# Optimization experiments

Hardware: AMD Instinct MI355X
Metric: run time of the kernel (lower is better)

Reference implementation:

```python
"""Hybrid bidirectional encoder trunk (2 layers) with parallel head groups.

Each layer: RMSNorm -> one combined input projection whose columns are split
between a multi-scale centred pooling mixer (4 channel groups, windows 2/4/8/16)
and a bidirectional order-2 Hyena long-convolution mixer -> concatenated
group outputs -> one output projection -> residual; then RMSNorm -> SwiGLU
FFN -> residual. 16 learned meta tokens are prepended before layer 1 and
dropped after the final RMSNorm.

Inputs:  x_prompt (BATCH, SEQ, D_MODEL), x_sample (DEC_BATCH, DEC_SEQ, D_MODEL),
         weights (leading DEPTH axis for per-layer arrays).
Outputs: (y_prompt (BATCH, SEQ, D_MODEL), y_sample (DEC_BATCH, DEC_SEQ, D_MODEL)).
"""
import math
import jax, jax.numpy as jnp
from jax import lax

D_MODEL = 2048
BATCH = 4
SEQ = 4096
DEPTH = 2
DEC_BATCH = 2
DEC_SEQ = 8192

N_META = 16
POOL_WIDTH = D_MODEL // 2
POOL_WINDOWS = (2, 4, 8, 16)
N_POOL_GROUPS = len(POOL_WINDOWS)
POOL_GROUP = POOL_WIDTH // N_POOL_GROUPS
HYENA_WIDTH = D_MODEL - POOL_WIDTH
HYENA_ORDER = 2
N_HYENA_PROJ = HYENA_ORDER + 1
SHORT_CONV = 3
FILTER_EMB = 33
FILTER_BANDS = (FILTER_EMB - 1) // 2
FILTER_WIDTH = 64
N_DIRS = 2
DECAY_TARGET = 1e-2
FAST_DECAY_PCT = 0.3
SLOW_DECAY_PCT = 1.5
IN_WIDTH = POOL_WIDTH + N_HYENA_PROJ * HYENA_WIDTH
FILTER_OUT = HYENA_ORDER * N_DIRS * HYENA_WIDTH
D_FF = -(-8 * D_MODEL // (3 * 256)) * 256
EPS = 1e-6


def rmsnorm(x, g):
    x32 = x.astype(jnp.float32)
    y = x32 * lax.rsqrt(jnp.mean(x32 * x32, axis=-1, keepdims=True) + EPS)
    return (y * g.astype(jnp.float32)).astype(x.dtype)


def pool_mixer(u, pool_w, pool_scale):
    B, L, C = u.shape
    u32 = u.astype(jnp.float32)
    cs = jnp.concatenate([jnp.zeros((B, 1, C), jnp.float32), jnp.cumsum(u32, axis=1)], axis=1)
    pos = jnp.arange(L)
    outs = []
    for g, w in enumerate(POOL_WINDOWS):
        lo = jnp.clip(pos - w // 2, 0, L)
        hi = jnp.clip(pos + w // 2, 0, L)
        csg = cs[..., g * POOL_GROUP:(g + 1) * POOL_GROUP]
        cnt = (hi - lo).astype(jnp.float32)[None, :, None]
        mean = (jnp.take(csg, hi, axis=1) - jnp.take(csg, lo, axis=1)) / cnt
        outs.append(mean - u32[..., g * POOL_GROUP:(g + 1) * POOL_GROUP])
    d = jnp.stack(outs, axis=2)
    y = jnp.einsum('blgc,gcd->blgd', d, pool_w.astype(jnp.float32)).reshape(B, L, C)
    return (y * pool_scale.astype(jnp.float32)).astype(u.dtype)


def short_conv(u, w, b):
    up = jnp.pad(u, ((0, 0), (1, 1), (0, 0)))
    return up[:, :-2] * w[0] + up[:, 1:-1] * w[1] + up[:, 2:] * w[2] + b


def hyena_filters(L, w1, b1, w2, b2, w3, b3, freq, w4):
    f32 = jnp.float32
    n = jnp.arange(L, dtype=f32)
    t = n / (L - 1)
    ang = (2.0 * math.pi / L) * n[:, None] * jnp.linspace(1e-4, FILTER_BANDS - 1, FILTER_BANDS, dtype=f32)[None, :]
    z = jnp.concatenate([t[:, None], jnp.cos(ang), -jnp.sin(ang)], axis=-1)
    fr = freq.astype(f32)
    h = jnp.sin(fr * (z @ w1.astype(f32) + b1.astype(f32)))
    h = jnp.sin(fr * (h @ w2.astype(f32) + b2.astype(f32)))
    h = jnp.sin(fr * (h @ w3.astype(f32) + b3.astype(f32)))
    k = (h @ w4.astype(f32)).reshape(L, HYENA_ORDER, N_DIRS, HYENA_WIDTH)
    deltas = jnp.linspace(math.log(DECAY_TARGET) / SLOW_DECAY_PCT,
                          math.log(DECAY_TARGET) / FAST_DECAY_PCT, HYENA_WIDTH, dtype=f32)
    decay = jnp.exp(-t[:, None] * jnp.abs(deltas)[None, :])
    return k * decay[:, None, None, :]


def long_conv(u, kf, kb, skip):
    B, L, C = u.shape
    u32 = u.astype(jnp.float32)
    kfull = jnp.concatenate([kf, jnp.zeros((1, C), jnp.float32), kb[:0:-1]], axis=0)
    U = jnp.fft.rfft(u32, n=2 * L, axis=1)
    K = jnp.fft.rfft(kfull, n=2 * L, axis=0)
    y = jnp.fft.irfft(U * K[None], n=2 * L, axis=1)[:, :L]
    return (y + u32 * skip.astype(jnp.float32)).astype(u.dtype)


def hyena_mixer(u, conv_w, conv_b, w1, b1, w2, b2, w3, b3, freq, w4, skip):
    L = u.shape[1]
    uc = short_conv(u, conv_w, conv_b)
    v, x1, x2 = jnp.split(uc, N_HYENA_PROJ, axis=-1)
    k = hyena_filters(L, w1, b1, w2, b2, w3, b3, freq, w4)
    z = x1 * long_conv(v, k[:, 0, 0], k[:, 0, 1], skip[0])
    return x2 * long_conv(z, k[:, 1, 0], k[:, 1, 1], skip[1])


def trunk(x, meta_tokens, norm1_g, in_proj, pool_w, pool_scale, hy_conv_w, hy_conv_b,
          flt_w1, flt_b1, flt_w2, flt_b2, flt_w3, flt_b3, flt_freq, flt_w4, hy_skip,
          out_proj, norm2_g, w_gate, w_up, w_down, final_g):
    B = x.shape[0]
    meta = jnp.broadcast_to(meta_tokens[None].astype(x.dtype), (B, N_META, D_MODEL))
    h = jnp.concatenate([meta, x], axis=1)
    for l in range(DEPTH):
        hn = rmsnorm(h, norm1_g[l])
        proj = hn @ in_proj[l]
        a = pool_mixer(proj[..., :POOL_WIDTH], pool_w[l], pool_scale[l])
        b = hyena_mixer(proj[..., POOL_WIDTH:], hy_conv_w[l], hy_conv_b[l],
                        flt_w1[l], flt_b1[l], flt_w2[l], flt_b2[l], flt_w3[l], flt_b3[l],
                        flt_freq[l], flt_w4[l], hy_skip[l])
        h = h + jnp.concatenate([a, b], axis=-1) @ out_proj[l]
        hn = rmsnorm(h, norm2_g[l])
        h = h + (jax.nn.silu(hn @ w_gate[l]) * (hn @ w_up[l])) @ w_down[l]
    return rmsnorm(h, final_g)[:, N_META:]


def setup_inputs(seed: int = 0) -> dict:
    key = jax.random.key(seed)
    ks = jax.random.split(key, 32)
    f32 = jnp.float32
    nrm = lambda k, shape, s: jax.random.normal(k, shape, f32) * s
    return {
        'x_prompt': nrm(ks[0], (BATCH, SEQ, D_MODEL), 1.0),
        'x_sample': nrm(ks[1], (DEC_BATCH, DEC_SEQ, D_MODEL), 1.0),
        'meta_tokens': nrm(ks[2], (N_META, D_MODEL), 1.0),
        'norm1_g': 1.0 + nrm(ks[3], (DEPTH, D_MODEL), 0.02),
        'in_proj': nrm(ks[4], (DEPTH, D_MODEL, IN_WIDTH), D_MODEL ** -0.5),
        'pool_w': nrm(ks[5], (DEPTH, N_POOL_GROUPS, POOL_GROUP, POOL_GROUP), POOL_GROUP ** -0.5),
        'pool_scale': 1.0 + nrm(ks[6], (DEPTH, POOL_WIDTH), 0.02),
        'hy_conv_w': nrm(ks[7], (DEPTH, SHORT_CONV, N_HYENA_PROJ * HYENA_WIDTH), SHORT_CONV ** -0.5),
        'hy_conv_b': nrm(ks[8], (DEPTH, N_HYENA_PROJ * HYENA_WIDTH), 0.02),
        'flt_w1': nrm(ks[9], (DEPTH, FILTER_EMB, FILTER_WIDTH), FILTER_EMB ** -0.5),
        'flt_b1': nrm(ks[10], (DEPTH, FILTER_WIDTH), 0.02),
        'flt_w2': nrm(ks[11], (DEPTH, FILTER_WIDTH, FILTER_WIDTH), FILTER_WIDTH ** -0.5),
        'flt_b2': nrm(ks[12], (DEPTH, FILTER_WIDTH), 0.02),
        'flt_w3': nrm(ks[13], (DEPTH, FILTER_WIDTH, FILTER_WIDTH), FILTER_WIDTH ** -0.5),
        'flt_b3': nrm(ks[14], (DEPTH, FILTER_WIDTH), 0.02),
        'flt_freq': 1.0 + nrm(ks[15], (DEPTH, FILTER_WIDTH), 0.02),
        'flt_w4': nrm(ks[16], (DEPTH, FILTER_WIDTH, FILTER_OUT), 0.05 * FILTER_WIDTH ** -0.5),
        'hy_skip': nrm(ks[17], (DEPTH, HYENA_ORDER, HYENA_WIDTH), 0.1),
        'out_proj': nrm(ks[18], (DEPTH, D_MODEL, D_MODEL), D_MODEL ** -0.5),
        'norm2_g': 1.0 + nrm(ks[19], (DEPTH, D_MODEL), 0.02),
        'w_gate': nrm(ks[20], (DEPTH, D_MODEL, D_FF), D_MODEL ** -0.5),
        'w_up': nrm(ks[21], (DEPTH, D_MODEL, D_FF), D_MODEL ** -0.5),
        'w_down': nrm(ks[22], (DEPTH, D_FF, D_MODEL), D_FF ** -0.5),
        'final_g': 1.0 + nrm(ks[23], (D_MODEL,), 0.02),
    }


def reference(x_prompt, x_sample, meta_tokens, norm1_g, in_proj, pool_w, pool_scale,
              hy_conv_w, hy_conv_b, flt_w1, flt_b1, flt_w2, flt_b2, flt_w3, flt_b3,
              flt_freq, flt_w4, hy_skip, out_proj, norm2_g, w_gate, w_up, w_down, final_g):
    y_prompt = trunk(x_prompt, meta_tokens, norm1_g, in_proj, pool_w, pool_scale, hy_conv_w, hy_conv_b,
                     flt_w1, flt_b1, flt_w2, flt_b2, flt_w3, flt_b3, flt_freq, flt_w4, hy_skip,
                     out_proj, norm2_g, w_gate, w_up, w_down, final_g)
    y_sample = trunk(x_sample, meta_tokens, norm1_g, in_proj, pool_w, pool_scale, hy_conv_w, hy_conv_b,
                     flt_w1, flt_b1, flt_w2, flt_b2, flt_w3, flt_b3, flt_freq, flt_w4, hy_skip,
                     out_proj, norm2_g, w_gate, w_up, w_down, final_g)
    return (y_prompt, y_sample)
```

## Files before the change

### kernel.hip

```cpp
#include <hip/hip_runtime.h>
#include <hip/hip_cooperative_groups.h>
#include <cstdio>
namespace cg = cooperative_groups;

#ifndef PHMASK
#define PHMASK 511
#endif
#ifndef SUB
#define SUB 7
#endif
#ifndef REPMASK
#define REPMASK 0
#endif
#ifndef MEGA
#define MEGA 1
#endif

#define LAS __attribute__((address_space(3)))
typedef unsigned short bf16_t;
typedef short bf16x8 __attribute__((ext_vector_type(8)));
typedef float f32x4 __attribute__((ext_vector_type(4)));
typedef float f32x16 __attribute__((ext_vector_type(16)));
typedef unsigned u32x4 __attribute__((ext_vector_type(4)));
typedef unsigned u32x2 __attribute__((ext_vector_type(2)));

constexpr int DM = 2048, TREAL = 32768, TTOK = 32864, TP = 33024, DFF = 5632;
constexpr int NTHREADS = 512;
constexpr int LDS_BYTES = 147456;
constexpr float EPSN = 1e-6f;

constexpr size_t WS_TAIL = 0;
constexpr size_t WS_XA   = WS_TAIL + (size_t)256 * DM * 4;
constexpr size_t WS_WIN  = WS_XA + (size_t)TP * DM * 2;
constexpr size_t WS_WOUT = WS_WIN + (size_t)4096 * DM * 2;
constexpr size_t WS_WGU  = WS_WOUT + (size_t)DM * DM * 2;
constexpr size_t WS_WDN  = WS_WGU + (size_t)2 * DFF * DM * 2;
constexpr size_t WS_H3   = WS_WDN + (size_t)DM * DFF * 2;
constexpr size_t WS_W4T  = WS_H3 + (size_t)(8208 + 4112) * 64 * 4;
constexpr size_t WS_BIG  = WS_W4T + (size_t)4096 * 64 * 4;
constexpr size_t WS_P    = WS_BIG;
constexpr size_t WS_UT   = WS_P + (size_t)TP * 1024 * 2;
constexpr size_t WS_GFS  = WS_UT + (size_t)3072 * TP * 2;
constexpr size_t WS_GFP  = WS_GFS + (size_t)2048 * 16416 * 2;
constexpr size_t WS_HID  = WS_BIG;
constexpr size_t WS_END  = WS_BIG + (size_t)TP * DFF * 2;
static_assert(WS_GFP + (size_t)2048 * 8224 * 2 <= WS_END, "big region");

struct Params {
    const float* in[24];
    float* out;
    unsigned char* ws;
};
typedef const __attribute__((address_space(4))) unsigned long long* kseg_t;
struct DP {
    kseg_t ks; int tid, bid, nb;
    __device__ __forceinline__ const float* in_(int k) const { return (const float*)ks[k]; }
    __device__ __forceinline__ float* out_() const { return (float*)ks[24]; }
    __device__ __forceinline__ unsigned char* ws_() const { return (unsigned char*)ks[25]; }
};

__device__ __forceinline__ unsigned cvt_pk_bf16(float lo, float hi) { unsigned r; asm volatile("v_cvt_pk_bf16_f32 %0, %1, %2" : "=v"(r) : "v"(lo), "v"(hi)); return r; }
__device__ __forceinline__ bf16_t f2bf(float f) { return (bf16_t)(cvt_pk_bf16(f, 0.f) & 0xffffu); }
__device__ __forceinline__ float bf2f(unsigned v) { return __uint_as_float(v << 16); }
__device__ __forceinline__ float bflo(unsigned w) { return __uint_as_float(w << 16); }
__device__ __forceinline__ float bfhi(unsigned w) { return __uint_as_float(w & 0xffff0000u); }
__device__ __forceinline__ float wave_sum(float v) {
#pragma unroll
    for (int o = 32; o >= 1; o >>= 1) v += __shfl_xor(v, o);
    return v;
}
__device__ __forceinline__ int seq_rbase(int sq) { return sq < 4 ? sq * 4096 : 16384 + (sq - 4) * 8192; }
__device__ __forceinline__ int seq_row(int sq, int p) { return p < 16 ? TREAL + 16 * sq + p : seq_rbase(sq) + p - 16; }

namespace pg8 {
constexpr int BM = 256, BK = 64, HALF = 128, HTB = HALF * BK * 2, STAGE_BYTES = 8 * HTB, NXCD = 8, WGM = 8;
__device__ __forceinline__ int lds_byte(int r, int c) { const int st = (r >> 4) * 2 + (c >> 5), rr = r & 15, cc = c & 31, ob = rr * 64 + cc * 2; return st * 1024 + (ob ^ (((ob >> 9) & 1) << 5)); }
__device__ __forceinline__ void stage_rc(int b, int& R, int& C) { const int st = b / 1024, sb = b % 1024, swz = sb ^ (((sb >> 9) & 1) << 5); R = (st >> 1) * 16 + swz / 64; C = (st & 1) * 32 + (swz % 64) / 2; }
__device__ __forceinline__ int perm32(int rho) { const int n = rho >> 4, i = rho & 15; return 8 * (i >> 2) + 4 * n + (i & 3); }

struct Unit { const char* a; const char* b; int pm, pn, prob; };
struct Prob { const bf16_t* A; const bf16_t* Bt; int nM, nN; };
struct Sched2 {
    const bf16_t* A0; const bf16_t* B0; const bf16_t* A1; const bf16_t* B1; int nM0, nN0, nM1, nN1, nwg0, nwg1; int K, G, c;
    __device__ __forceinline__ void init(const Prob& p0, const Prob& p1, int K_, int G_, int c_) { A0 = p0.A; B0 = p0.Bt; A1 = p1.A; B1 = p1.Bt; nM0 = p0.nM; nN0 = p0.nN; nM1 = p1.nM; nN1 = p1.nN;
        nwg0 = nM0 * nN0; nwg1 = nM1 * nN1; K = K_; G = G_; c = c_; }
    __device__ __forceinline__ bool next(int i, Unit& u) const {
        long L = (long)i * G + c; int q = 0;
        if (L >= nwg0) { L -= nwg0; q = 1; if (L >= nwg1) return false; }
        const int nM = q ? nM1 : nM0, nN = q ? nN1 : nN0, nw = q ? nwg1 : nwg0;
        int wgid = (int)L; { const int qq = nw / NXCD, r = nw % NXCD, xcd = wgid % NXCD, off = wgid / NXCD; wgid = (xcd < r ? xcd * (qq + 1) : r * (qq + 1) + (xcd - r) * qq) + off; }
        const int nig = WGM * nN, gid = wgid / nig, fm = gid * WGM, gsz = (nM - fm) < WGM ? (nM - fm) : WGM;
        u.pm = fm + ((wgid % nig) % gsz); u.pn = (wgid % nig) / gsz; u.prob = q;
        const size_t tstep = (size_t)BM * K * 2;
        u.a = (const char*)(q ? A1 : A0) + (size_t)u.pm * tstep; u.b = (const char*)(q ? B1 : B0) + (size_t)u.pn * tstep;
        return true;
    }
};

struct EpiStore {
    static constexpr bool PERM = true;
    bf16_t* O[2]; int ldc[2];
    __device__ __forceinline__ void operator()(const f32x4 (&acc)[2][2][4][2], const Unit& u, int wr, int wc, int fr, int fq) const {
        bf16_t* base = u.prob ? O[1] : O[0]; const int ld = u.prob ? ldc[1] : ldc[0];
        const int row0 = u.pm * BM + wr * 64 + fr, col0 = u.pn * BM + wc * 32 + 8 * fq;
#pragma unroll
        for (int ai = 0; ai < 2; ++ai)
#pragma unroll
            for (int m = 0; m < 4; ++m) { bf16_t* rowp = base + (size_t)(row0 + ai * HALF + m * 16) * ld + col0;
#pragma unroll
                for (int bj = 0; bj < 2; ++bj) { const f32x4 v0 = acc[ai][bj][m][0], v1 = acc[ai][bj][m][1];
                    u32x4 w; w.x = cvt_pk_bf16(v0[0], v0[1]); w.y = cvt_pk_bf16(v0[2], v0[3]); w.z = cvt_pk_bf16(v1[0], v1[1]); w.w = cvt_pk_bf16(v1[2], v1[3]);
                    *(u32x4*)(rowp + bj * HALF) = w; } }
    }
};
struct EpiResid {
    static constexpr bool PERM = false;
    float* hmain; float* htail;
    __device__ __forceinline__ void operator()(const f32x4 (&acc)[2][2][4][2], const Unit& u, int wr, int wc, int fr, int fq) const {
        float* base = (u.pm < TREAL / BM) ? hmain + (size_t)u.pm * BM * DM : htail;
        const int row0 = wr * 64 + fr, col0 = u.pn * BM + wc * 32 + 4 * fq;
#pragma unroll
        for (int ai = 0; ai < 2; ++ai)
#pragma unroll
            for (int m = 0; m < 4; ++m) { float* rowp = base + (size_t)(row0 + ai * HALF + m * 16) * DM + col0;
#pragma unroll
                for (int bj = 0; bj < 2; ++bj)
#pragma unroll
                    for (int n = 0; n < 2; ++n) { f32x4* p = (f32x4*)(rowp + bj * HALF + n * 16); *p = *p + acc[ai][bj][m][n]; } }
    }
};
struct EpiSwiGLU {
    static constexpr bool PERM = true;
    bf16_t* O;
    __device__ __forceinline__ void operator()(const f32x4 (&acc)[2][2][4][2], const Unit& u, int wr, int wc, int fr, int fq) const {
        const int row0 = u.pm * BM + wr * 64 + fr, col0 = u.pn * HALF + wc * 32 + 8 * fq;
#pragma unroll
        for (int ai = 0; ai < 2; ++ai)
#pragma unroll
            for (int m = 0; m < 4; ++m) { bf16_t* rowp = O + (size_t)(row0 + ai * HALF + m * 16) * DFF + col0;
                float r[8];
#pragma unroll
                for (int n = 0; n < 2; ++n)
#pragma unroll
                    for (int e = 0; e < 4; ++e) { const float g = acc[ai][0][m][n][e], up = acc[ai][1][m][n][e];
                        r[n * 4 + e] = g * __builtin_amdgcn_rcpf(1.0f + __expf(-g)) * up; }
                u32x4 w; w.x = cvt_pk_bf16(r[0], r[1]); w.y = cvt_pk_bf16(r[2], r[3]); w.z = cvt_pk_bf16(r[4], r[5]); w.w = cvt_pk_bf16(r[6], r[7]);
                *(u32x4*)rowp = w; }
    }
};

template <class Epi, class Sched>
__device__ __forceinline__ void gemm_phase(const DP& p, LAS unsigned char* lds, const Sched& S, const Epi& E) {
    const int tid = p.tid, wid = __builtin_amdgcn_readfirstlane(tid >> 6), lane = tid & 63, wr = wid >> 2, wc = wid & 3, fr = lane & 15, fq = lane >> 4;
    const int K = S.K, nt = K / BK;
    unsigned voffA[2], voffB[2];
#pragma unroll
    for (int i = 0; i < 2; ++i) { int R, C; stage_rc(tid * 16 + i * 8192, R, C); const int Rb = Epi::PERM ? ((R & ~31) + perm32(R & 31)) : R;
        voffA[i] = (unsigned)(R * K + C) * 2u; voffB[i] = (unsigned)(Rb * K + C) * 2u; }
    const size_t kstep = (size_t)(BK * 2);
    const size_t hstep = (size_t)HALF * K * 2;
    const unsigned ldsw = (unsigned)wid * 1024u;
    const int aoff = lds_byte(wr * 64 + fr, fq * 8), boff = lds_byte(wc * 32 + fr, fq * 8);
#define PG8_SA(b, h) (((b) * 2 + (h)) * HTB)
#define PG8_SB(b, h) ((4 + (b) * 2 + (h)) * HTB)
#define PG8_STAGE(bufoff, gbase, voff) do { _Pragma("unroll") for (int _i = 0; _i < 2; ++_i) \
        __builtin_amdgcn_global_load_lds((const unsigned*)((const char*)(gbase) + (voff)[_i]), (LAS unsigned*)(lds + (bufoff) + ldsw + _i * 8192), 16, 0, 0); } while (0)
#define PG8_LDA(dst, b, h) do { _Pragma("unroll") for (int m = 0; m < 4; ++m) _Pragma("unroll") for (int k = 0; k < 2; ++k) dst[m][k] = *(const LAS bf16x8*)(lds + PG8_SA(b, h) + aoff + m * 2048 + k * 1024); } while (0)
#define PG8_LDB(dst, b, h) do { _Pragma("unroll") for (int n = 0; n < 2; ++n) _Pragma("unroll") for (int k = 0; k < 2; ++k) dst[n][k] = *(const LAS bf16x8*)(lds + PG8_SB(b, h) + boff + n * 2048 + k * 1024); } while (0)
#define PG8_MMA(ai, bj, At, Bt) do { __builtin_amdgcn_s_setprio(1); _Pragma("unroll") for (int m = 0; m < 4; ++m) _Pragma("unroll") for (int n = 0; n < 2; ++n) _Pragma("unroll") for (int k = 0; k < 2; ++k) \
        acc[ai][bj][m][n] = __builtin_amdgcn_mfma_f32_16x16x32_bf16(Bt[n][k], At[m][k], acc[ai][bj][m][n], 0, 0, 0); __builtin_amdgcn_s_setprio(0); } while (0)
#define PG8_WAIT_V(n) asm volatile("s_waitcnt vmcnt(" #n ")" ::: "memory")
#define PG8_WAIT_L(n) asm volatile("s_waitcnt lgkmcnt(" #n ")" ::: "memory")
#define PG8_BAR __builtin_amdgcn_s_barrier()
#define PG8_SCHED __builtin_amdgcn_sched_barrier(0)
    Unit cur, nxt; int ui = 0;
    if (!S.next(0, cur)) return;
    f32x4 acc[2][2][4][2];
#pragma unroll
    for (int a = 0; a < 2; ++a)
#pragma unroll
        for (int b = 0; b < 2; ++b)
#pragma unroll
            for (int m = 0; m < 4; ++m)
#pragma unroll
                for (int n = 0; n < 2; ++n) acc[a][b][m][n] = (f32x4){0.f, 0.f, 0.f, 0.f};
    bf16x8 At[4][2], B0[2][2], B1[2][2];
    const char* cA = cur.a; const char* cB = cur.b;
    PG8_STAGE(PG8_SB(0, 0), cB, voffB); PG8_STAGE(PG8_SA(0, 0), cA, voffA); PG8_STAGE(PG8_SB(0, 1), cB + hstep, voffB); PG8_STAGE(PG8_SA(0, 1), cA + hstep, voffA);
    if (wr == 1) PG8_BAR;
    PG8_WAIT_V(4); PG8_BAR;
    PG8_STAGE(PG8_SB(1, 0), cB + kstep, voffB); PG8_STAGE(PG8_SA(1, 0), cA + kstep, voffA); PG8_STAGE(PG8_SB(1, 1), cB + hstep + kstep, voffB);
    PG8_WAIT_V(6); PG8_BAR;
    for (;;) {
        const bool has_next = S.next(ui + 1, nxt);
        const char* nA = has_next ? nxt.a : cA; const char* nB = has_next ? nxt.b : cB;
        for (int t = 0; t < nt; t += 2) {
            const bool last = (t == nt - 2);
            const char* a1 = cA + (size_t)(t + 1) * kstep;
            const char* a2 = last ? nA : cA + (size_t)(t + 2) * kstep; const char* b2 = last ? nB : cB + (size_t)(t + 2) * kstep;
            const char* a3 = a2 + kstep; const char* b3 = b2 + kstep;
            PG8_LDB(B0, 0, 0); PG8_SCHED; PG8_LDA(At, 0, 0); PG8_STAGE(PG8_SA(1, 1), a1 + hstep, voffA);
            PG8_WAIT_L(8); PG8_BAR; PG8_WAIT_L(0); PG8_MMA(0, 0, At, B0); PG8_BAR; PG8_SCHED;
            PG8_LDB(B1, 0, 1); PG8_STAGE(PG8_SB(0, 0), b2, voffB);
            PG8_BAR; PG8_WAIT_L(0); PG8_MMA(0, 1, At, B1); PG8_BAR;
            PG8_LDA(At, 0, 1); PG8_STAGE(PG8_SA(0, 0), a2, voffA);
            PG8_BAR; PG8_WAIT_L(0); PG8_MMA(1, 0, At, B0); PG8_BAR; PG8_SCHED;
            PG8_STAGE(PG8_SB(0, 1), b2 + hstep, voffB);
            PG8_WAIT_V(6); PG8_BAR; PG8_MMA(1, 1, At, B1); PG8_BAR;
            PG8_LDB(B0, 1, 0); PG8_SCHED; PG8_LDA(At, 1, 0); PG8_STAGE(PG8_SA(0, 1), a2 + hstep, voffA);
            PG8_WAIT_L(8); PG8_BAR; PG8_WAIT_L(0); PG8_MMA(0, 0, At, B0); PG8_BAR; PG8_SCHED;
            PG8_LDB(B1, 1, 1); PG8_STAGE(PG8_SB(1, 0), b3, voffB);
            PG8_BAR; PG8_WAIT_L(0); PG8_MMA(0, 1, At, B1); PG8_BAR;
            PG8_LDA(At, 1, 1); PG8_STAGE(PG8_SA(1, 0), a3, voffA);
            PG8_BAR; PG8_WAIT_L(0); PG8_MMA(1, 0, At, B0); PG8_BAR; PG8_SCHED;
            PG8_STAGE(PG8_SB(1, 1), b3 + hstep, voffB);
            PG8_WAIT_V(6); PG8_BAR; PG8_MMA(1, 1, At, B1); PG8_BAR;
        }
        E(acc, cur, wr, wc, fr, fq);
        if (!has_next) break;
#pragma unroll
        for (int a = 0; a < 2; ++a)
#pragma unroll
            for (int b = 0; b < 2; ++b)
#pragma unroll
                for (int m = 0; m < 4; ++m)
#pragma unroll
                    for (int n = 0; n < 2; ++n) acc[a][b][m][n] = (f32x4){0.f, 0.f, 0.f, 0.f};
        cur = nxt; cA = nA; cB = nB; ++ui;
    }
    PG8_WAIT_V(0);
    if (wr == 0) PG8_BAR;
    PG8_BAR;
#undef PG8_SA
#undef PG8_SB
#undef PG8_STAGE
#undef PG8_LDA
#undef PG8_LDB
#undef PG8_MMA
#undef PG8_WAIT_V
#undef PG8_WAIT_L
#undef PG8_BAR
#undef PG8_SCHED
}
}

__device__ __forceinline__ void norm_rows(const DP& p, int mode, const float* gain) {
    const int lane = p.tid & 63, gw = p.bid * 8 + (p.tid >> 6), nw = p.nb * 8;
    float* tail = (float*)(p.ws_() + WS_TAIL); bf16_t* hn = (bf16_t*)(p.ws_() + WS_XA);
    const int nrows = (mode == 2) ? TREAL : TP;
    f32x4 g[8];
#pragma unroll
    for (int j = 0; j < 8; ++j) g[j] = *(const f32x4*)(gain + 4 * (lane + 64 * j));
    for (int r = gw; r < nrows; r += nw) {
        if (r >= TTOK) {
#pragma unroll
            for (int j = 0; j < 8; ++j) { *(u32x2*)(hn + (size_t)r * DM + 4 * (lane + 64 * j)) = (u32x2){0u, 0u};
                if (mode == 0) *(f32x4*)(tail + (size_t)(r - TREAL) * DM + 4 * (lane + 64 * j)) = (f32x4){0.f, 0.f, 0.f, 0.f}; }
            continue;
        }
        float* hrow = (r < TREAL) ? p.out_() + (size_t)r * DM : tail + (size_t)(r - TREAL) * DM;
        const float* src = hrow;
        if (mode == 0) src = (r < 16384) ? p.in_(0) + (size_t)r * DM : (r < TREAL) ? p.in_(1) + (size_t)(r - 16384) * DM : p.in_(2) + (size_t)((r - TREAL) & 15) * DM;
        f32x4 v[8]; float ss = 0.f;
#pragma unroll
        for (int j = 0; j < 8; ++j) { v[j] = *(const f32x4*)(src + 4 * (lane + 64 * j)); ss += v[j][0] * v[j][0] + v[j][1] * v[j][1] + v[j][2] * v[j][2] + v[j][3] * v[j][3]; }
        ss = wave_sum(ss);
        const float rstd = 1.0f / sqrtf(ss * (1.0f / DM) + EPSN);
#pragma unroll
        for (int j = 0; j < 8; ++j) {
            const f32x4 o = v[j] * rstd * g[j];
            if (mode == 0) *(f32x4*)(hrow + 4 * (lane + 64 * j)) = v[j];
            if (mode == 2) *(f32x4*)(hrow + 4 * (lane + 64 * j)) = o;
            else { u32x2 w; w.x = cvt_pk_bf16(o[0], o[1]); w.y = cvt_pk_bf16(o[2], o[3]); *(u32x2*)(hn + (size_t)r * DM + 4 * (lane + 64 * j)) = w; }
        }
    }
}

__device__ __forceinline__ void transpose_cvt(const DP& p, LAS unsigned char* lds, const float* src, int K, int N, bf16_t* dst, int ldd, int koff, int mode) {
    LAS float* tile = (LAS float*)lds;
    const int tid = p.tid, nkt = K / 64, nnt = N / 64;
    for (int t = p.bid; t < nkt * nnt; t += p.nb) {
        const int k0 = (t / nnt) * 64, n0 = (t % nnt) * 64;
#pragma unroll
        for (int it = 0; it < 2; ++it) { const int e = tid + it * 512, kk = e >> 4, n4 = e & 15;
            const f32x4 v = *(const f32x4*)(src + (size_t)(k0 + kk) * N + n0 + 4 * n4);
            tile[kk * 65 + 4 * n4 + 0] = v[0]; tile[kk * 65 + 4 * n4 + 1] = v[1]; tile[kk * 65 + 4 * n4 + 2] = v[2]; tile[kk * 65 + 4 * n4 + 3] = v[3]; }
        __syncthreads();
        { const int nn = tid >> 3, k8 = tid & 7; float f[8];
#pragma unroll
          for (int j = 0; j < 8; ++j) f[j] = tile[(8 * k8 + j) * 65 + nn];
          const int n = n0 + nn; const int drow = (mode == 0) ? n : ((n >> 7) * 256 + (n & 127) + (mode == 2 ? 128 : 0));
          u32x4 w; w.x = cvt_pk_bf16(f[0], f[1]); w.y = cvt_pk_bf16(f[2], f[3]); w.z = cvt_pk_bf16(f[4], f[5]); w.w = cvt_pk_bf16(f[6], f[7]);
          *(u32x4*)(dst + (size_t)drow * ldd + koff + k0 + 8 * k8) = w; }
        __syncthreads();
    }
}
__device__ __forceinline__ void fold_pool(const DP& p, const float* pw, const float* sc, const float* wo, bf16_t* dst) {
    const int tid = p.tid;
    for (int it = p.bid; it < 512; it += p.nb) {
        const int g = it >> 7, c8 = (it >> 2) & 31, n = (it & 3) * 512 + tid;
        float acc[8];
#pragma unroll
        for (int e = 0; e < 8; ++e) acc[e] = 0.f;
        const float* pwr = pw + (size_t)(g * 256 + c8 * 8) * 256;
        for (int d = 0; d < 256; ++d) {
            const float wv = wo[(size_t)(g * 256 + d) * DM + n] * sc[g * 256 + d];
#pragma unroll
            for (int e = 0; e < 8; ++e) acc[e] += pwr[e * 256 + d] * wv;
        }
        u32x4 w; w.x = cvt_pk_bf16(acc[0], acc[1]); w.y = cvt_pk_bf16(acc[2], acc[3]); w.z = cvt_pk_bf16(acc[4], acc[5]); w.w = cvt_pk_bf16(acc[6], acc[7]);
        *(u32x4*)(dst + (size_t)n * DM + g * 256 + c8 * 8) = w;
    }
}
__device__ __forceinline__ void prep_weights(const DP& p, LAS unsigned char* lds, int l) {
    transpose_cvt(p, lds, p.in_(4) + (size_t)l * DM * 4096, DM, 4096, (bf16_t*)(p.ws_() + WS_WIN), DM, 0, 0);
    transpose_cvt(p, lds, p.in_(18) + (size_t)l * DM * DM + (size_t)1024 * DM, 1024, DM, (bf16_t*)(p.ws_() + WS_WOUT), DM, 1024, 0);
    transpose_cvt(p, lds, p.in_(20) + (size_t)l * DM * DFF, DM, DFF, (bf16_t*)(p.ws_() + WS_WGU), DM, 0, 1);
    transpose_cvt(p, lds, p.in_(21) + (size_t)l * DM * DFF, DM, DFF, (bf16_t*)(p.ws_() + WS_WGU), DM, 0, 2);
    transpose_cvt(p, lds, p.in_(22) + (size_t)l * DFF * DM, DFF, DM, (bf16_t*)(p.ws_() + WS_WDN), DFF, 0, 0);
    fold_pool(p, p.in_(5) + (size_t)l * 4 * 256 * 256, p.in_(6) + (size_t)l * 1024, p.in_(18) + (size_t)l * DM * DM, (bf16_t*)(p.ws_() + WS_WOUT));
    { const float* w4 = p.in_(16) + (size_t)l * 64 * 4096; float* w4t = (float*)(p.ws_() + WS_W4T);
      for (int i = p.bid * NTHREADS + p.tid; i < 4096 * 64; i += p.nb * NTHREADS) w4t[i] = w4[(size_t)(i & 63) * 4096 + (i >> 6)]; }
}

__device__ __forceinline__ void mlp_layer(LAS float* hl, int lane, int nin, const float* w, const float* b, const float* fr) {
    float acc[64];
#pragma unroll
    for (int j = 0; j < 64; ++j) acc[j] = b[j];
#pragma unroll 1
    for (int i = 0; i < nin; ++i) {
        const float hv = hl[i * 64 + lane];
#pragma unroll
        for (int j = 0; j < 64; ++j) acc[j] += hv * w[i * 64 + j];
    }
#pragma unroll
    for (int j = 0; j < 64; ++j) hl[j * 64 + lane] = __sinf(fr[j] * acc[j]);
}
__device__ __forceinline__ void filter_h3(const DP& p, LAS unsigned char* lds, int l) {
    const int lane = p.tid & 63, wv = __builtin_amdgcn_readfirstlane(p.tid >> 6), gw = __builtin_amdgcn_readfirstlane(p.bid * 8 + (p.tid >> 6)), nw = p.nb * 8;
    const float* w1 = p.in_(9) + (size_t)l * 33 * 64; const float* b1 = p.in_(10) + l * 64;
    const float* w2 = p.in_(11) + (size_t)l * 64 * 64; const float* b2 = p.in_(12) + l * 64;
    const float* w3 = p.in_(13) + (size_t)l * 64 * 64; const float* b3 = p.in_(14) + l * 64;
    const float* fr = p.in_(15) + l * 64;
    float* h3 = (float*)(p.ws_() + WS_H3);
    LAS float* hl = (LAS float*)lds + wv * 4096;
    for (int item = gw; item < 129 + 65; item += nw) {
        const int tr = item < 129 ? 1 : 0, tile = tr ? item : item - 129, L = tr ? 8208 : 4112;
        const int n = tile * 64 + lane; const bool valid = n < L;
        const float nf = (float)n, t = nf / (float)(L - 1);
        hl[lane] = t;
#pragma unroll
        for (int b = 0; b < 16; ++b) { const float band = 1e-4f + (float)b * ((15.0f - 1e-4f) / 15.0f);
            const float ang = (6.283185307179586f / (float)L) * nf * band; hl[(1 + b) * 64 + lane] = __cosf(ang); hl[(17 + b) * 64 + lane] = -__sinf(ang); }
        mlp_layer(hl, lane, 33, w1, b1, fr);
        mlp_layer(hl, lane, 64, w2, b2, fr);
        mlp_layer(hl, lane, 64, w3, b3, fr);
        if (valid) { float* o = h3 + (size_t)((tr ? 0 : 8208) + n) * 64;
#pragma unroll
            for (int j = 0; j < 16; ++j) *(f32x4*)(o + 4 * j) = (f32x4){hl[(4 * j) * 64 + lane], hl[(4 * j + 1) * 64 + lane], hl[(4 * j + 2) * 64 + lane], hl[(4 * j + 3) * 64 + lane]}; }
    }
}
__device__ __forceinline__ bf16x8 cvt8(const f32x4 a, const f32x4 b) { u32x4 o; o.x = cvt_pk_bf16(a[0], a[1]); o.y = cvt_pk_bf16(a[2], a[3]); o.z = cvt_pk_bf16(b[0], b[1]); o.w = cvt_pk_bf16(b[2], b[3]); return __builtin_bit_cast(bf16x8, o); }
__device__ __forceinline__ void filter_gen(const DP& p, LAS unsigned char* lds, int l) {
    const int lane = p.tid & 63, wv = __builtin_amdgcn_readfirstlane(p.tid >> 6), gw = __builtin_amdgcn_readfirstlane(p.bid * 8 + (p.tid >> 6)), nw = p.nb * 8;
    const float* w4t = (const float*)(p.ws_() + WS_W4T); const float* h3 = (const float*)(p.ws_() + WS_H3);
    const float* skip = p.in_(17) + (size_t)l * 2 * 1024;
    LAS bf16_t* S = (LAS bf16_t*)(lds + wv * 8448);
    const int col = lane & 31, hh = lane >> 5;
    constexpr int NS = 2 * 65 * 8, NPI = 2 * 33 * 8;
    for (int item = gw; item < NS + NPI; item += nw) {
        const int tr = item < NS ? 1 : 0, it2 = tr ? item : item - NS;
        const int L = tr ? 8208 : 4112, GL = 2 * L;
        const int part = it2 & 7, bd = it2 >> 3, dir = bd & 1, b = bd >> 1, o = part >> 2, ct0 = (part & 3) * 8;
        const int nbase = 128 * b + dir;
        const float invL1 = 1.0f / (float)(L - 1);
        bf16x8 A[4][4];
#pragma unroll
        for (int r = 0; r < 4; ++r) {
            int n = nbase + 32 * r + col; n = n < L ? n : L - 1;
            const float* hr = h3 + (size_t)((tr ? 0 : 8208) + n) * 64 + 8 * hh;
#pragma unroll
            for (int s4 = 0; s4 < 4; ++s4) A[r][s4] = cvt8(*(const f32x4*)(hr + 16 * s4), *(const f32x4*)(hr + 16 * s4 + 4));
        }
        bf16_t* gbase = (bf16_t*)(p.ws_() + (tr ? WS_GFS : WS_GFP)) + (size_t)o * 1024 * GL;
        const int ebase = dir ? L + 128 * b : L - 128 * b - 128;
#pragma unroll 1
        for (int ct = 0; ct < 8; ++ct) {
            const int c = (ct0 + ct) * 32 + col;
            const float* wr = w4t + (size_t)(o * 2048 + dir * 1024 + c) * 64 + 8 * hh;
            bf16x8 Bf[4];
#pragma unroll
            for (int s4 = 0; s4 < 4; ++s4) Bf[s4] = cvt8(*(const f32x4*)(wr + 16 * s4), *(const f32x4*)(wr + 16 * s4 + 4));
            const float d0 = -3.0701134573253946f, d1 = -15.350567286626973f;
            const float kc = -fabsf(d0 + (float)c * ((d1 - d0) / 1023.0f)) * 1.4426950408889634f;
            const float sk = skip[o * 1024 + c];
#pragma unroll
            for (int r = 0; r < 4; ++r) {
                f32x16 acc;
#pragma unroll
                for (int i = 0; i < 16; ++i) acc[i] = 0.f;
#pragma unroll
                for (int s4 = 0; s4 < 4; ++s4) acc = __builtin_amdgcn_mfma_f32_32x32x16_bf16(A[r][s4], Bf[s4], acc, 0, 0, 0);
#pragma unroll
                for (int q = 0; q < 4; ++q) {
                    const int nl0 = 32 * r + 8 * q + 4 * hh;
                    float v[4];
#pragma unroll
                    for (int e = 0; e < 4; ++e) { const int n = nbase + nl0 + e; const float t = (float)n * invL1;
                        float x = acc[4 * q + e] * __builtin_amdgcn_exp2f(t * kc);
                        if (dir == 0 && n == 0) x += sk;
                        v[e] = n < L ? x : 0.f; }
                    u32x2 w;
                    if (dir) { w.x = cvt_pk_bf16(v[0], v[1]); w.y = cvt_pk_bf16(v[2], v[3]); *(LAS u32x2*)(S + col * 132 + nl0) = w; }
                    else     { w.x = cvt_pk_bf16(v[3], v[2]); w.y = cvt_pk_bf16(v[1], v[0]); *(LAS u32x2*)(S + col * 132 + 124 - nl0) = w; }
                }
            }
#pragma unroll
            for (int u = 0; u < 8; ++u) {
                const int id = u * 64 + lane, colr = id >> 4, k = id & 15;
                const u32x2 lo = *(const LAS u32x2*)(S + colr * 132 + 8 * k), hi = *(const LAS u32x2*)(S + colr * 132 + 8 * k + 4);
                const int e0 = ebase + 8 * k;
                if (e0 >= 0 && e0 + 8 <= GL) *(u32x4*)(gbase + (size_t)((ct0 + ct) * 32 + colr) * GL + e0) = (u32x4){lo.x, lo.y, hi.x, hi.y};
            }
        }
    }
}

__device__ __forceinline__ void pool_acc(float (&s)[8], const u32x4 v, float sg) {
    s[0] += sg * bflo(v.x); s[1] += sg * bfhi(v.x); s[2] += sg * bflo(v.y); s[3] += sg * bfhi(v.y); s[4] += sg * bflo(v.z); s[5] += sg * bfhi(v.z); s[6] += sg * bflo(v.w); s[7] += sg * bfhi(v.w);
}
__device__ __forceinline__ void pool_window(const DP& p) {
    const bf16_t* P = (const bf16_t*)(p.ws_() + WS_P); bf16_t* mix = (bf16_t*)(p.ws_() + WS_XA);
    const int total = (4 * 257 + 2 * 513) * 128;
    for (int idx = p.bid * NTHREADS + p.tid; idx < total; idx += p.nb * NTHREADS) {
        const int run = idx >> 7, c8 = idx & 127;
        int sq, r, L;
        if (run < 4 * 257) { sq = run / 257; r = run - sq * 257; L = 4112; } else { const int r2 = run - 4 * 257; sq = 4 + r2 / 513; r = r2 - (sq - 4) * 513; L = 8208; }
        const int hw = 1 << (c8 >> 5), p0 = 16 * r;
        const bf16_t* Pc = P + 8 * c8;
        float s[8];
#pragma unroll
        for (int e = 0; e < 8; ++e) s[e] = 0.f;
        { const int lo = p0 - hw < 0 ? 0 : p0 - hw, hi = p0 + hw > L ? L : p0 + hw;
          for (int q = lo; q < hi; ++q) pool_acc(s, *(const u32x4*)(Pc + (size_t)seq_row(sq, q) * 1024), 1.0f); }
#pragma unroll 4
        for (int i = 0; i < 16; ++i) {
            const int pp = p0 + i;
            const int lo = pp - hw < 0 ? 0 : pp - hw, hi = pp + hw > L ? L : pp + hw;
            const float inv = 1.0f / (float)(hi - lo);
            const int row = seq_row(sq, pp);
            const u32x4 v = *(const u32x4*)(Pc + (size_t)row * 1024);
            u32x4 w;
            w.x = cvt_pk_bf16(s[0] * inv - bflo(v.x), s[1] * inv - bfhi(v.x)); w.y = cvt_pk_bf16(s[2] * inv - bflo(v.y), s[3] * inv - bfhi(v.y));
            w.z = cvt_pk_bf16(s[4] * inv - bflo(v.z), s[5] * inv - bfhi(v.z)); w.w = cvt_pk_bf16(s[6] * inv - bflo(v.w), s[7] * inv - bfhi(v.w));
            *(u32x4*)(mix + (size_t)row * DM + 8 * c8) = w;
            if (pp + hw < L) pool_acc(s, *(const u32x4*)(Pc + (size_t)seq_row(sq, pp + hw) * 1024), 1.0f);
            if (pp - hw >= 0) pool_acc(s, *(const u32x4*)(Pc + (size_t)seq_row(sq, pp - hw) * 1024), -1.0f);
        }
    }
}

constexpr int HYH_U = 0, HYH_FB = 35840, HYH_ZB = HYH_FB + 33280, HYH_RED = HYH_ZB + 512, HYH_SIZE = HYH_RED + 1024;
static_assert(2 * HYH_SIZE <= LDS_BYTES, "hyena LDS");
constexpr int FPAD = 176;
template <int TR> struct HG;
template <> struct HG<1> { static constexpr int L = 8208, B = 2, NSB = 16, BSE = 8720, NIN = 513, SQ0 = 4; };
template <> struct HG<0> { static constexpr int L = 4112, B = 4, NSB = 8,  BSE = 4416, NIN = 257, SQ0 = 0; };
__device__ __forceinline__ int uphys(int q) { return q + 8 * (q >> 7); }

struct ARaw { u32x2 w01, w23, w45; };
__device__ __forceinline__ ARaw hy_raw_a(const LAS unsigned char* p8) { ARaw r; r.w01 = *(const LAS u32x2*)p8; r.w23 = *(const LAS u32x2*)(p8 + 8); r.w45 = *(const LAS u32x2*)(p8 + 16); return r; }
__device__ __forceinline__ bf16x8 hy_fin_a(const ARaw& r, bool dsel, unsigned bsh) {
    const unsigned s0 = dsel ? r.w01.y : r.w01.x, s1 = dsel ? r.w23.x : r.w01.y, s2 = dsel ? r.w23.y : r.w23.x, s3 = dsel ? r.w45.x : r.w23.y, s4 = dsel ? r.w45.y : r.w45.x;
    u32x4 o; o.x = __builtin_amdgcn_alignbit(s1, s0, bsh); o.y = __builtin_amdgcn_alignbit(s2, s1, bsh); o.z = __builtin_amdgcn_alignbit(s3, s2, bsh); o.w = __builtin_amdgcn_alignbit(s4, s3, bsh);
    return __builtin_bit_cast(bf16x8, o);
}
template <int TR>
__device__ __forceinline__ void hy_conv(LAS unsigned char* hl, int wq, int lane, f32x16 (&acc)[4]) {
    typedef HG<TR> G;
    const LAS unsigned char* Ub = hl + HYH_U; const LAS unsigned char* FBb = hl + HYH_FB;
    const int n = lane & 31, h = lane >> 5;
    const int sbi = n % G::NSB, beta = n / G::NSB, sb0 = wq * G::NSB;
    const int abase = FPAD + (G::L - 1) - n + 8 * h;
    const int ab2 = 2 * abase, ab8 = ab2 & ~7; const bool dsel = (ab2 & 4) != 0; const unsigned bsh = (ab2 & 2) ? 16u : 0u;
    constexpr int KS = (G::L - 16) / 16 + 8 * (G::NSB - 1) + 1, NIT = (KS + 1) / 2, NOUT = (NIT + 3) / 4;
    const int dlo = 128 * sb0 - (G::L - 16);
    constexpr int MMAX = (G::L - 16) / 128;
#pragma unroll
    for (int r = 0; r < 4; ++r)
#pragma unroll
        for (int i = 0; i < 16; ++i) acc[r][i] = 0.f;
    bf16x8 qe[4], qo[4];
#pragma unroll
    for (int r = 0; r < 4; ++r) { qe[r] = hy_fin_a(hy_raw_a(FBb + (ab8 - 2 * (dlo + 32 * r))), dsel, bsh); qo[r] = hy_fin_a(hy_raw_a(FBb + (ab8 - 2 * (dlo + 16 + 32 * r))), dsel, bsh); }
    const int ub2 = 2 * (beta * G::BSE + 8 * h);
    int M = sbi + MMAX;
    const LAS unsigned char* zb = hl + HYH_ZB + 256;
#define HY_PB(MM, first) ({ const bool v_ = (first) ? ((unsigned)(MM) <= (unsigned)MMAX) : ((unsigned)((MM) - 1) < (unsigned)MMAX); v_ ? (Ub + ub2 + 272 * (MM)) : zb; })
    const LAS unsigned char* pb0 = HY_PB(M, true); const LAS unsigned char* pb1 = HY_PB(M, false);
    bf16x8 be = *(const LAS bf16x8*)pb0, bo = *(const LAS bf16x8*)(pb1 - 2 * (16 + 8));
    const LAS unsigned char* pa = FBb + (ab8 - 2 * (dlo + 128));
#pragma unroll 1
    for (int I = 0; I < NOUT; ++I) {
        const LAS unsigned char* pn0 = HY_PB(M - 1, true); const LAS unsigned char* pn1 = HY_PB(M - 1, false);
#pragma unroll
        for (int j = 0; j < 4; ++j) {
            const ARaw ra = hy_raw_a(pa - 2 * (32 * j)), rb = hy_raw_a(pa - 2 * (32 * j + 16));
            bf16x8 nbe, nbo;
            if (j < 3) { nbe = *(const LAS bf16x8*)(pb1 - 2 * (32 * (j + 1) + 8)); nbo = *(const LAS bf16x8*)(pb1 - 2 * (32 * (j + 1) + 16 + 8)); }
            else       { nbe = *(const LAS bf16x8*)pn0;                            nbo = *(const LAS bf16x8*)(pn1 - 2 * (16 + 8)); }
#pragma unroll
            for (int r = 0; r < 4; ++r) acc[r] = __builtin_amdgcn_mfma_f32_32x32x16_bf16(qe[(j + r) & 3], be, acc[r], 0, 0, 0);
#pragma unroll
            for (int r = 0; r < 4; ++r) acc[r] = __builtin_amdgcn_mfma_f32_32x32x16_bf16(qo[(j + r) & 3], bo, acc[r], 0, 0, 0);
            qe[j] = hy_fin_a(ra, dsel, bsh); qo[j] = hy_fin_a(rb, dsel, bsh);
            be = nbe; bo = nbo;
        }
        pa -= 256; pb0 = pn0; pb1 = pn1; --M;
    }
#undef HY_PB
    {
        f32x16 at;
#pragma unroll
        for (int i = 0; i < 16; ++i) at[i] = 0.f;
        constexpr int MS = (G::NIN + 3) / 4;
        const int m0 = wq * MS, m1 = (m0 + MS < G::NIN) ? m0 + MS : G::NIN;
        const bool colv = n < G::B;
        const int ut2 = 2 * ((colv ? n : 0) * G::BSE + 8 * h);
#pragma unroll 2
        for (int m = m0; m < m1; ++m) {
            const int d = (G::L - 16) - 16 * m;
            const bf16x8 a = hy_fin_a(hy_raw_a(FBb + (ab8 - 2 * d)), dsel, bsh);
            const bf16x8 b = *(const LAS bf16x8*)(colv ? Ub + ut2 + 2 * (16 * m + 8 * ((16 * m) >> 7)) : zb);
            at = __builtin_amdgcn_mfma_f32_32x32x16_bf16(a, b, at, 0, 0, 0);
        }
        LAS float* RED = (LAS float*)(hl + HYH_RED);
        if (colv) {
#pragma unroll
            for (int i = 0; i < 8; ++i) { const int arow = (i & 3) + 8 * (i >> 2) + 4 * h; RED[(wq * 16 + arow) * 4 + n] = at[i]; }
        }
    }
}
template <int TR>
__device__ __forceinline__ void hy_load_stream(const DP& p, LAS unsigned char* hl, int lt, int l, int k, int c, bool toU) {
    typedef HG<TR> G;
    const int ch = k * 1024 + c;
    const float* cw = p.in_(7) + (size_t)l * 3 * 3072; const float* cb = p.in_(8) + (size_t)l * 3072;
    const float w0 = cw[ch], w1 = cw[3072 + ch], w2 = cw[2 * 3072 + ch], bb = cb[ch];
    const bf16_t* src = (const bf16_t*)(p.ws_() + WS_UT) + (size_t)ch * TP;
    LAS bf16_t* U = (LAS bf16_t*)(hl + HYH_U); LAS bf16_t* X = (LAS bf16_t*)(hl + HYH_FB);
    constexpr int nch = G::L / 8;
    for (int idx = lt; idx < G::B * nch; idx += 256) {
        const int b = idx / nch, q = idx - b * nch, p0 = 8 * q, sq = G::SQ0 + b;
        const int moff = TREAL + 16 * sq, roff = seq_rbase(sq);
        const int off = p0 < 16 ? moff + p0 : roff + p0 - 16;
        const u32x4 v = *(const u32x4*)(src + off);
        float x[10];
        x[0] = (p0 == 0) ? 0.f : bf2f(p0 == 16 ? src[moff + 15] : src[off - 1]);
        x[9] = (p0 + 8 >= G::L) ? 0.f : bf2f(p0 + 8 == 16 ? src[roff] : src[off + 8]);
        x[1] = bflo(v.x); x[2] = bfhi(v.x); x[3] = bflo(v.y); x[4] = bfhi(v.y); x[5] = bflo(v.z); x[6] = bfhi(v.z); x[7] = bflo(v.w); x[8] = bfhi(v.w);
        float y[8];
#pragma unroll
        for (int j = 0; j < 8; ++j) y[j] = w0 * x[j] + w1 * x[j + 1] + w2 * x[j + 2] + bb;
        u32x4 w; w.x = cvt_pk_bf16(y[0], y[1]); w.y = cvt_pk_bf16(y[2], y[3]); w.z = cvt_pk_bf16(y[4], y[5]); w.w = cvt_pk_bf16(y[6], y[7]);
        LAS bf16_t* dst = toU ? U + b * G::BSE + uphys(p0) : X + b * G::L + p0;
        *(LAS u32x4*)dst = w;
    }
}
template <int TR>
__device__ __forceinline__ void hy_load_filter(const DP& p, LAS unsigned char* hl, int lt, int o, int c) {
    typedef HG<TR> G;
    constexpr int GL = 2 * G::L;
    const bf16_t* gf = (const bf16_t*)(p.ws_() + (TR ? WS_GFS : WS_GFP)) + ((size_t)o * 1024 + c) * GL;
    LAS bf16_t* FB = (LAS bf16_t*)(hl + HYH_FB);
    if (lt < FPAD / 8) *(LAS u32x4*)(FB + 8 * lt) = (u32x4){0u, 0u, 0u, 0u};
    for (int idx = lt; idx < GL / 8; idx += 256) *(LAS u32x4*)(FB + FPAD + 8 * idx) = *(const u32x4*)(gf + 8 * idx);
}
template <int TR>
__device__ __forceinline__ void hy_items(const DP& p, LAS unsigned char* lds, int l, int vcu) {
    typedef HG<TR> G;
    const int tid = p.tid, lane = tid & 63, wave = __builtin_amdgcn_readfirstlane(tid >> 6), hf = wave >> 2, wq = wave & 3, lt = tid & 255;
    LAS unsigned char* hl = lds + hf * HYH_SIZE;
    LAS bf16_t* U = (LAS bf16_t*)(hl + HYH_U); const LAS bf16_t* X = (const LAS bf16_t*)(hl + HYH_FB); const LAS float* RED = (const LAS float*)(hl + HYH_RED);
    bf16_t* UT = (bf16_t*)(p.ws_() + WS_UT);
    const int n = lane & 31, hh = lane >> 5, sbi = n % G::NSB, beta = n / G::NSB, sb = wq * G::NSB + sbi;
    for (int pit = vcu; pit < 512; pit += p.nb) {
        const int c = 2 * pit + hf;
        if (lt < 32) *(LAS u32x4*)(hl + HYH_ZB + 16 * lt) = (u32x4){0u, 0u, 0u, 0u};
        hy_load_stream<TR>(p, hl, lt, l, 0, c, true);
        hy_load_filter<TR>(p, hl, lt, 0, c);
        __syncthreads();
        f32x16 acc[4];
        hy_conv<TR>(hl, wq, lane, acc);
        __syncthreads();
        hy_load_stream<TR>(p, hl, lt, l, 1, c, false);
        __syncthreads();
#pragma unroll
        for (int r = 0; r < 4; ++r)
#pragma unroll
            for (int qd = 0; qd < 4; ++qd) {
                const int t0 = 128 * sb + 32 * r + 8 * qd + 4 * hh;
                const u32x2 xv = *(const LAS u32x2*)(X + beta * G::L + t0);
                u32x2 w; w.x = cvt_pk_bf16(bflo(xv.x) * acc[r][4 * qd], bfhi(xv.x) * acc[r][4 * qd + 1]); w.y = cvt_pk_bf16(bflo(xv.y) * acc[r][4 * qd + 2], bfhi(xv.y) * acc[r][4 * qd + 3]);
                *(LAS u32x2*)(U + beta * G::BSE + uphys(t0)) = w;
            }
        if (lt < 16 * G::B) { const int a = lt & 15, b = lt >> 4; float y = 0.f;
#pragma unroll
            for (int w = 0; w < 4; ++w) y += RED[(w * 16 + a) * 4 + b];
            const int t = (G::L - 16) + a;
            U[b * G::BSE + uphys(t)] = f2bf(bf2f(X[b * G::L + t]) * y); }
        __syncthreads();
        hy_load_filter<TR>(p, hl, lt, 1, c);
        __syncthreads();
        hy_conv<TR>(hl, wq, lane, acc);
        __syncthreads();
        hy_load_stream<TR>(p, hl, lt, l, 2, c, false);
        __syncthreads();
        bf16_t* orow = UT + (size_t)c * TP;
#pragma unroll
        for (int r = 0; r < 4; ++r)
#pragma unroll
            for (int qd = 0; qd < 4; ++qd) {
                const int t0 = 128 * sb + 32 * r + 8 * qd + 4 * hh;
                const u32x2 xv = *(const LAS u32x2*)(X + beta * G::L + t0);
                u32x2 w; w.x = cvt_pk_bf16(bflo(xv.x) * acc[r][4 * qd], bfhi(xv.x) * acc[r][4 * qd + 1]); w.y = cvt_pk_bf16(bflo(xv.y) * acc[r][4 * qd + 2], bfhi(xv.y) * acc[r][4 * qd + 3]);
                *(u32x2*)(orow + seq_row(G::SQ0 + beta, t0)) = w;
            }
        if (lt < 16 * G::B) { const int a = lt & 15, b = lt >> 4; float y = 0.f;
#pragma unroll
            for (int w = 0; w < 4; ++w) y += RED[(w * 16 + a) * 4 + b];
            const int t = (G::L - 16) + a;
            orow[seq_row(G::SQ0 + b, t)] = f2bf(bf2f(X[b * G::L + t]) * y); }
        __syncthreads();
    }
}
__device__ __forceinline__ void hyena_phase(const DP& p, LAS unsigned char* lds, int l) {
    const int Gd = p.nb, bx = p.bid;
    const int vcu = (Gd % 8 == 0) ? (bx % 8) * (Gd / 8) + bx / 8 : bx;
    hy_items<1>(p, lds, l, vcu);
    hy_items<0>(p, lds, l, vcu);
}
__device__ __forceinline__ void hyena_transpose(const DP& p, LAS unsigned char* lds) {
    const bf16_t* UT = (const bf16_t*)(p.ws_() + WS_UT); bf16_t* mix = (bf16_t*)(p.ws_() + WS_XA);
    LAS bf16_t* tile = (LAS bf16_t*)lds;
    const int tid = p.tid;
    for (int t = p.bid; t < 16 * (TP / 64); t += p.nb) {
        const int c0 = (t & 15) * 64, t0 = (t >> 4) * 64;
        { const int cc = tid >> 3, t8 = tid & 7;
          *(LAS u32x4*)(tile + cc * 72 + 8 * t8) = *(const u32x4*)(UT + (size_t)(c0 + cc) * TP + t0 + 8 * t8); }
        __syncthreads();
        { const int tt = tid >> 3, c8 = tid & 7; unsigned w[4];
#pragma unroll
          for (int j = 0; j < 4; ++j) w[j] = (unsigned)tile[(8 * c8 + 2 * j) * 72 + tt] | ((unsigned)tile[(8 * c8 + 2 * j + 1) * 72 + tt] << 16);
          *(u32x4*)(mix + (size_t)(t0 + tt) * DM + 1024 + c0 + 8 * c8) = (u32x4){w[0], w[1], w[2], w[3]}; }
        __syncthreads();
    }
}

constexpr int NPHASES = 17;
__device__ __forceinline__ void run_phase(const DP& p, LAS unsigned char* lds, int ph) {
    const int l = (ph == 0) ? 0 : (ph - 1) / 8, jj = (ph - 1) % 8, k = (ph == 0) ? 0 : (jj < 2 ? jj + 1 : (jj == 2 ? 8 : jj));
    const int G = p.nb, cbx = p.bid;
    bf16_t* XA = (bf16_t*)(p.ws_() + WS_XA);
    switch (k) {
#if (PHMASK >> 0) & 1
    case 0: {
#if SUB & 1
        norm_rows(p, 0, p.in_(3));
#endif
#if SUB & 2
        prep_weights(p, lds, 0);
#endif
#if SUB & 4
        __syncthreads(); filter_h3(p, lds, 0);
#endif
    } break;
#endif
#if (PHMASK >> 1) & 1
    case 1: {
        pg8::Prob p0{XA, (const bf16_t*)(p.ws_() + WS_WIN), TP / 256, 4};
        pg8::Prob p1{(const bf16_t*)(p.ws_() + WS_WIN) + (size_t)1024 * DM, XA, 12, TP / 256};
        pg8::Sched2 S; S.init(p0, p1, DM, G, cbx);
        pg8::EpiStore E{{(bf16_t*)(p.ws_() + WS_P), (bf16_t*)(p.ws_() + WS_UT)}, {1024, TP}};
        pg8::gemm_phase<pg8::EpiStore, pg8::Sched2>(p, lds, S, E);
        __syncthreads(); filter_gen(p, lds, l);
    } break;
#endif
#if (PHMASK >> 2) & 1
    case 2: {
        hyena_phase(p, lds, l);
        pool_window(p);
    } break;
#endif
#if (PHMASK >> 8) & 1
    case 8: hyena_transpose(p, lds); break;
#endif
#if (PHMASK >> 3) & 1
    case 3: {
        pg8::Prob p0{XA, (const bf16_t*)(p.ws_() + WS_WOUT), l == 0 ? TP / 256 : TREAL / 256, DM / 256};
        pg8::Prob p1{XA, XA, 0, 0};
        pg8::Sched2 S; S.init(p0, p1, DM, G, cbx);
        pg8::EpiResid E{p.out_(), (float*)(p.ws_() + WS_TAIL)};
        pg8::gemm_phase<pg8::EpiResid, pg8::Sched2>(p, lds, S, E);
    } break;
#endif
#if (PHMASK >> 4) & 1
    case 4: norm_rows(p, 1, p.in_(19) + (size_t)l * DM); break;
#endif
#if (PHMASK >> 5) & 1
    case 5: {
        pg8::Prob p0{XA, (const bf16_t*)(p.ws_() + WS_WGU), l == 0 ? TP / 256 : TREAL / 256, 2 * DFF / 256};
        pg8::Prob p1{XA, XA, 0, 0};
        pg8::Sched2 S; S.init(p0, p1, DM, G, cbx);
        pg8::EpiSwiGLU E{(bf16_t*)(p.ws_() + WS_HID)};
        pg8::gemm_phase<pg8::EpiSwiGLU, pg8::Sched2>(p, lds, S, E);
    } break;
#endif
#if (PHMASK >> 6) & 1
    case 6: {
        pg8::Prob p0{(const bf16_t*)(p.ws_() + WS_HID), (const bf16_t*)(p.ws_() + WS_WDN), l == 0 ? TP / 256 : TREAL / 256, DM / 256};
        pg8::Prob p1{XA, XA, 0, 0};
        pg8::Sched2 S; S.init(p0, p1, DFF, G, cbx);
        pg8::EpiResid E{p.out_(), (float*)(p.ws_() + WS_TAIL)};
        pg8::gemm_phase<pg8::EpiResid, pg8::Sched2>(p, lds, S, E);
    } break;
#endif
#if (PHMASK >> 7) & 1
    case 7: {
        if (l == 0) { norm_rows(p, 1, p.in_(3) + DM); prep_weights(p, lds, 1); __syncthreads(); filter_h3(p, lds, 1); }
        else norm_rows(p, 2, p.in_(23));
    } break;
#endif
    }
}

__global__ void __launch_bounds__(NTHREADS, 2) mega_fwd(Params pk, int ph_lo, int ph_hi) {
    DP p;
    extern __shared__ __attribute__((aligned(16))) unsigned char lds_raw[];
    LAS unsigned char* lds = (LAS unsigned char*)lds_raw;
    cg::grid_group grid = cg::this_grid();
    for (int ph = ph_lo; ph < ph_hi; ++ph) {
        { kseg_t ks = (kseg_t)__builtin_amdgcn_kernarg_segment_ptr(); int t = threadIdx.x, b = blockIdx.x, n = gridDim.x;
          asm volatile("" : "+s"(ks), "+v"(t), "+s"(b), "+s"(n));
          p.ks = ks; p.tid = t; p.bid = b; p.nb = n; }
        run_phase(p, lds, ph);
#if REPMASK
        { const int j2 = (ph - 1) % 8, kk = (ph == 0) ? 0 : (j2 < 2 ? j2 + 1 : (j2 == 2 ? 8 : j2));
          if (((REPMASK >> kk) & 1) && ph != 16) { grid.sync(); run_phase(p, lds, ph); } }
#endif
        if (ph + 1 < ph_hi) grid.sync();
    }
}

extern "C" void kernel_launch(void* const* d_in, const int* in_sizes, int n_in, void* d_out, int out_size, void* d_ws, size_t ws_size, hipStream_t stream) {
    static int grid = 0;
    if (grid == 0) {
        if (n_in != 24 || ws_size < WS_END) { fprintf(stderr, "kernel_launch: need 24 inputs and %zu bytes of workspace (got %d, %zu)\n", (size_t)WS_END, n_in, ws_size); grid = -1; return; }
        int dev = 0, cus = 0, per_cu = 0;
        hipGetDevice(&dev);
        hipDeviceGetAttribute(&cus, hipDeviceAttributeMultiprocessorCount, dev);
        if (hipFuncSetAttribute((const void*)mega_fwd, hipFuncAttributeMaxDynamicSharedMemorySize, LDS_BYTES) != hipSuccess) { fprintf(stderr, "hipFuncSetAttribute failed\n"); grid = -1; return; }
        hipOccupancyMaxActiveBlocksPerMultiprocessor(&per_cu, (const void*)mega_fwd, NTHREADS, LDS_BYTES);
        if (per_cu < 1) per_cu = 1;
        (void)hipGetLastError();
        grid = cus;
    }
    if (grid < 0) return;
    Params p{};
    for (int i = 0; i < 24; ++i) p.in[i] = (const float*)d_in[i];
    p.out = (float*)d_out; p.ws = (unsigned char*)d_ws;
#if MEGA
    int lo = 0, hi = NPHASES;
    void* args[] = {&p, &lo, &hi};
    hipError_t e = hipLaunchCooperativeKernel((const void*)mega_fwd, dim3(grid), dim3(NTHREADS), args, LDS_BYTES, stream);
    if (e != hipSuccess) fprintf(stderr, "cooperative launch failed: %s (grid %d)\n", hipGetErrorString(e), grid);
#else
    for (int ph = 0; ph < NPHASES; ++ph) hipLaunchKernelGGL(mega_fwd, dim3(grid), dim3(NTHREADS), LDS_BYTES, stream, p, ph, ph + 1);
#endif
}
```

Measured before the change: 9.511 ms.

## Add hierarchical XCD grid barrier, split-K tail GEMMs, and prefetch in Hyena loads

Replaces cooperative grid.sync between phases with a custom two-level barrier: blocks first meet on a per-XCD counter, then one leader per XCD meets at a global counter. The meta-token tail rows of the out-proj and down-proj GEMMs move to a separate split-K pass that accumulates with atomics, so that small tile no longer holds up the main GEMM. Hyena stream and filter loads now issue grouped global loads before the LDS writes, the conv loop software-pipelines its A-fragment reads, and the filter-gen epilogue is simplified. The custom barrier relies on spin-waits with a timeout, and the atomic split-K sums in a nondeterministic order.

Result: faster. 9.145 ms (-3.8%).

```diff
diff --git a/kernel.hip b/kernel.hip
--- a/kernel.hip
+++ b/kernel.hip
@@ -11,6 +11,9 @@
 #endif
 #ifndef REPMASK
 #define REPMASK 0
+#endif
+#ifndef HYREP
+#define HYREP 1
 #endif
 #ifndef MEGA
 #define MEGA 1
@@ -43,8 +46,9 @@
 constexpr size_t WS_GFS  = WS_UT + (size_t)3072 * TP * 2;
 constexpr size_t WS_GFP  = WS_GFS + (size_t)2048 * 16416 * 2;
 constexpr size_t WS_HID  = WS_BIG;
-constexpr size_t WS_END  = WS_BIG + (size_t)TP * DFF * 2;
-static_assert(WS_GFP + (size_t)2048 * 8224 * 2 <= WS_END, "big region");
+constexpr size_t WS_BAR  = WS_BIG + (size_t)TP * DFF * 2;
+constexpr size_t WS_END  = WS_BAR + 16384;
+static_assert(WS_GFP + (size_t)2048 * 8224 * 2 <= WS_BAR, "big region");
 
 struct Params {
     const float* in[24];
@@ -81,9 +85,9 @@
 struct Unit { const char* a; const char* b; int pm, pn, prob; };
 struct Prob { const bf16_t* A; const bf16_t* Bt; int nM, nN; };
 struct Sched2 {
-    const bf16_t* A0; const bf16_t* B0; const bf16_t* A1; const bf16_t* B1; int nM0, nN0, nM1, nN1, nwg0, nwg1; int K, G, c;
+    const bf16_t* A0; const bf16_t* B0; const bf16_t* A1; const bf16_t* B1; int nM0, nN0, nM1, nN1, nwg0, nwg1; int K, ld, G, c;
     __device__ __forceinline__ void init(const Prob& p0, const Prob& p1, int K_, int G_, int c_) { A0 = p0.A; B0 = p0.Bt; A1 = p1.A; B1 = p1.Bt; nM0 = p0.nM; nN0 = p0.nN; nM1 = p1.nM; nN1 = p1.nN;
-        nwg0 = nM0 * nN0; nwg1 = nM1 * nN1; K = K_; G = G_; c = c_; }
+        nwg0 = nM0 * nN0; nwg1 = nM1 * nN1; K = K_; ld = K_; G = G_; c = c_; }
     __device__ __forceinline__ bool next(int i, Unit& u) const {
         long L = (long)i * G + c; int q = 0;
         if (L >= nwg0) { L -= nwg0; q = 1; if (L >= nwg1) return false; }
@@ -126,7 +130,8 @@
 #pragma unroll
                 for (int bj = 0; bj < 2; ++bj)
 #pragma unroll
-                    for (int n = 0; n < 2; ++n) { f32x4* p = (f32x4*)(rowp + bj * HALF + n * 16); *p = *p + acc[ai][bj][m][n]; } }
+                    for (int n = 0; n < 2; ++n) { f32x4* p = (f32x4*)(rowp + bj * HALF + n * 16); *p = *p + acc[ai][bj][m][n]; }
+                asm volatile("" ::: "memory"); }
     }
 };
 struct EpiSwiGLU {
@@ -149,10 +154,36 @@
     }
 };
 
+struct SchedSplit {
+    const bf16_t* A; const bf16_t* Bt; int nN, nK, K, ld, G, c;
+    __device__ __forceinline__ bool next(int i, Unit& u) const {
+        const long L = (long)i * G + c; if (L >= nN * nK) return false;
+        const int pn = (int)L % nN, kc = (int)L / nN;
+        u.pm = TREAL / BM; u.pn = pn; u.prob = 0;
+        u.a = (const char*)(A + (size_t)u.pm * BM * ld + (size_t)kc * K); u.b = (const char*)(Bt + (size_t)pn * BM * ld + (size_t)kc * K);
+        return true;
+    }
+};
+struct EpiResidAtomic {
+    static constexpr bool PERM = false;
+    float* htail;
+    __device__ __forceinline__ void operator()(const f32x4 (&acc)[2][2][4][2], const Unit& u, int wr, int wc, int fr, int fq) const {
+        const int col0 = u.pn * BM + wc * 32 + 4 * fq;
+#pragma unroll
+        for (int m = 0; m < 4; ++m) { const int row = wr * 64 + m * 16 + fr;
+            if (row < 96) { float* rowp = htail + (size_t)row * DM + col0;
+#pragma unroll
+                for (int bj = 0; bj < 2; ++bj)
+#pragma unroll
+                    for (int n = 0; n < 2; ++n)
+#pragma unroll
+                        for (int e = 0; e < 4; ++e) atomicAdd(rowp + bj * HALF + n * 16 + e, acc[0][bj][m][n][e]); } }
+    }
+};
 template <class Epi, class Sched>
 __device__ __forceinline__ void gemm_phase(const DP& p, LAS unsigned char* lds, const Sched& S, const Epi& E) {
     const int tid = p.tid, wid = __builtin_amdgcn_readfirstlane(tid >> 6), lane = tid & 63, wr = wid >> 2, wc = wid & 3, fr = lane & 15, fq = lane >> 4;
-    const int K = S.K, nt = K / BK;
+    const int K = S.ld, nt = S.K / BK;
     unsigned voffA[2], voffB[2];
 #pragma unroll
     for (int i = 0; i < 2; ++i) { int R, C; stage_rc(tid * 16 + i * 8192, R, C); const int Rb = Epi::PERM ? ((R & ~31) + perm32(R & 31)) : R;
@@ -407,9 +438,8 @@
                     float v[4];
 #pragma unroll
                     for (int e = 0; e < 4; ++e) { const int n = nbase + nl0 + e; const float t = (float)n * invL1;
-                        float x = acc[4 * q + e] * __builtin_amdgcn_exp2f(t * kc);
-                        if (dir == 0 && n == 0) x += sk;
-                        v[e] = n < L ? x : 0.f; }
+                        v[e] = acc[4 * q + e] * __builtin_amdgcn_exp2f(t * kc); }
+                    if (r == 0 && q == 0) v[0] += (nbase + nl0 == 0 && dir == 0) ? sk : 0.f;
                     u32x2 w;
                     if (dir) { w.x = cvt_pk_bf16(v[0], v[1]); w.y = cvt_pk_bf16(v[2], v[3]); *(LAS u32x2*)(S + col * 132 + nl0) = w; }
                     else     { w.x = cvt_pk_bf16(v[3], v[2]); w.y = cvt_pk_bf16(v[1], v[0]); *(LAS u32x2*)(S + col * 132 + 124 - nl0) = w; }
@@ -420,7 +450,7 @@
                 const int id = u * 64 + lane, colr = id >> 4, k = id & 15;
                 const u32x2 lo = *(const LAS u32x2*)(S + colr * 132 + 8 * k), hi = *(const LAS u32x2*)(S + colr * 132 + 8 * k + 4);
                 const int e0 = ebase + 8 * k;
-                if (e0 >= 0 && e0 + 8 <= GL) *(u32x4*)(gbase + (size_t)((ct0 + ct) * 32 + colr) * GL + e0) = (u32x4){lo.x, lo.y, hi.x, hi.y};
+                if ((unsigned)e0 <= (unsigned)(GL - 8)) *(u32x4*)(gbase + (size_t)((ct0 + ct) * 32 + colr) * GL + e0) = (u32x4){lo.x, lo.y, hi.x, hi.y};
             }
         }
     }
@@ -479,6 +509,7 @@
 __device__ __forceinline__ void hy_conv(LAS unsigned char* hl, int wq, int lane, f32x16 (&acc)[4]) {
     typedef HG<TR> G;
     const LAS unsigned char* Ub = hl + HYH_U; const LAS unsigned char* FBb = hl + HYH_FB;
+    asm volatile("" : "+v"(lane));
     const int n = lane & 31, h = lane >> 5;
     const int sbi = n % G::NSB, beta = n / G::NSB, sb0 = wq * G::NSB;
     const int abase = FPAD + (G::L - 1) - n + 8 * h;
@@ -500,12 +531,13 @@
     const LAS unsigned char* pb0 = HY_PB(M, true); const LAS unsigned char* pb1 = HY_PB(M, false);
     bf16x8 be = *(const LAS bf16x8*)pb0, bo = *(const LAS bf16x8*)(pb1 - 2 * (16 + 8));
     const LAS unsigned char* pa = FBb + (ab8 - 2 * (dlo + 128));
+    ARaw rac = hy_raw_a(pa), rbc = hy_raw_a(pa - 32);
 #pragma unroll 1
     for (int I = 0; I < NOUT; ++I) {
         const LAS unsigned char* pn0 = HY_PB(M - 1, true); const LAS unsigned char* pn1 = HY_PB(M - 1, false);
 #pragma unroll
         for (int j = 0; j < 4; ++j) {
-            const ARaw ra = hy_raw_a(pa - 2 * (32 * j)), rb = hy_raw_a(pa - 2 * (32 * j + 16));
+            const ARaw ran = hy_raw_a(pa - 64 * (j + 1)), rbn = hy_raw_a(pa - 64 * (j + 1) - 32);
             bf16x8 nbe, nbo;
             if (j < 3) { nbe = *(const LAS bf16x8*)(pb1 - 2 * (32 * (j + 1) + 8)); nbo = *(const LAS bf16x8*)(pb1 - 2 * (32 * (j + 1) + 16 + 8)); }
             else       { nbe = *(const LAS bf16x8*)pn0;                            nbo = *(const LAS bf16x8*)(pn1 - 2 * (16 + 8)); }
@@ -513,8 +545,8 @@
             for (int r = 0; r < 4; ++r) acc[r] = __builtin_amdgcn_mfma_f32_32x32x16_bf16(qe[(j + r) & 3], be, acc[r], 0, 0, 0);
 #pragma unroll
             for (int r = 0; r < 4; ++r) acc[r] = __builtin_amdgcn_mfma_f32_32x32x16_bf16(qo[(j + r) & 3], bo, acc[r], 0, 0, 0);
-            qe[j] = hy_fin_a(ra, dsel, bsh); qo[j] = hy_fin_a(rb, dsel, bsh);
-            be = nbe; bo = nbo;
+            qe[j] = hy_fin_a(rac, dsel, bsh); qo[j] = hy_fin_a(rbc, dsel, bsh);
+            rac = ran; rbc = rbn; be = nbe; bo = nbo;
         }
         pa -= 256; pb0 = pn0; pb1 = pn1; --M;
     }
@@ -544,37 +576,59 @@
 template <int TR>
 __device__ __forceinline__ void hy_load_stream(const DP& p, LAS unsigned char* hl, int lt, int l, int k, int c, bool toU) {
     typedef HG<TR> G;
+    asm volatile("" : "+v"(lt));
     const int ch = k * 1024 + c;
     const float* cw = p.in_(7) + (size_t)l * 3 * 3072; const float* cb = p.in_(8) + (size_t)l * 3072;
     const float w0 = cw[ch], w1 = cw[3072 + ch], w2 = cw[2 * 3072 + ch], bb = cb[ch];
     const bf16_t* src = (const bf16_t*)(p.ws_() + WS_UT) + (size_t)ch * TP;
     LAS bf16_t* U = (LAS bf16_t*)(hl + HYH_U); LAS bf16_t* X = (LAS bf16_t*)(hl + HYH_FB);
-    constexpr int nch = G::L / 8;
-    for (int idx = lt; idx < G::B * nch; idx += 256) {
-        const int b = idx / nch, q = idx - b * nch, p0 = 8 * q, sq = G::SQ0 + b;
-        const int moff = TREAL + 16 * sq, roff = seq_rbase(sq);
-        const int off = p0 < 16 ? moff + p0 : roff + p0 - 16;
-        const u32x4 v = *(const u32x4*)(src + off);
-        float x[10];
-        x[0] = (p0 == 0) ? 0.f : bf2f(p0 == 16 ? src[moff + 15] : src[off - 1]);
-        x[9] = (p0 + 8 >= G::L) ? 0.f : bf2f(p0 + 8 == 16 ? src[roff] : src[off + 8]);
-        x[1] = bflo(v.x); x[2] = bfhi(v.x); x[3] = bflo(v.y); x[4] = bfhi(v.y); x[5] = bflo(v.z); x[6] = bfhi(v.z); x[7] = bflo(v.w); x[8] = bfhi(v.w);
-        float y[8];
-#pragma unroll
-        for (int j = 0; j < 8; ++j) y[j] = w0 * x[j] + w1 * x[j + 1] + w2 * x[j + 2] + bb;
-        u32x4 w; w.x = cvt_pk_bf16(y[0], y[1]); w.y = cvt_pk_bf16(y[2], y[3]); w.z = cvt_pk_bf16(y[4], y[5]); w.w = cvt_pk_bf16(y[6], y[7]);
-        LAS bf16_t* dst = toU ? U + b * G::BSE + uphys(p0) : X + b * G::L + p0;
-        *(LAS u32x4*)dst = w;
+    constexpr int nch = G::L / 8, NCH = G::B * nch, NI = (NCH + 255) / 256;
+    constexpr int GB = 3;
+#pragma unroll
+    for (int g0 = 0; g0 < NI; g0 += GB) {
+        u32x4 v[GB]; unsigned short xl[GB], xr[GB];
+#pragma unroll
+        for (int i = 0; i < GB; ++i) {
+            int idx = lt + 256 * (g0 + i); idx = idx < NCH ? idx : NCH - 1;
+            const int b = idx / nch, q = idx - b * nch, p0 = 8 * q, sq = G::SQ0 + b;
+            const int moff = TREAL + 16 * sq, roff = seq_rbase(sq);
+            const int off = p0 < 16 ? moff + p0 : roff + p0 - 16;
+            v[i] = *(const u32x4*)(src + off);
+            xl[i] = src[p0 == 0 ? off : (p0 == 16 ? moff + 15 : off - 1)];
+            xr[i] = src[p0 + 8 >= G::L ? off : (p0 + 8 == 16 ? roff : off + 8)];
+        }
+#pragma unroll
+        for (int i = 0; i < GB; ++i) {
+            const int idx = lt + 256 * (g0 + i);
+            if (g0 + i < NI && idx < NCH) {
+                const int b = idx / nch, q = idx - b * nch, p0 = 8 * q;
+                float x[10];
+                x[0] = (p0 == 0) ? 0.f : bf2f(xl[i]);
+                x[9] = (p0 + 8 >= G::L) ? 0.f : bf2f(xr[i]);
+                x[1] = bflo(v[i].x); x[2] = bfhi(v[i].x); x[3] = bflo(v[i].y); x[4] = bfhi(v[i].y); x[5] = bflo(v[i].z); x[6] = bfhi(v[i].z); x[7] = bflo(v[i].w); x[8] = bfhi(v[i].w);
+                float y[8];
+#pragma unroll
+                for (int j = 0; j < 8; ++j) y[j] = w0 * x[j] + w1 * x[j + 1] + w2 * x[j + 2] + bb;
+                u32x4 w; w.x = cvt_pk_bf16(y[0], y[1]); w.y = cvt_pk_bf16(y[2], y[3]); w.z = cvt_pk_bf16(y[4], y[5]); w.w = cvt_pk_bf16(y[6], y[7]);
+                LAS bf16_t* dst = toU ? U + b * G::BSE + uphys(p0) : X + b * G::L + p0;
+                *(LAS u32x4*)dst = w;
+            }
+        }
     }
 }
 template <int TR>
 __device__ __forceinline__ void hy_load_filter(const DP& p, LAS unsigned char* hl, int lt, int o, int c) {
     typedef HG<TR> G;
-    constexpr int GL = 2 * G::L;
+    constexpr int GL = 2 * G::L, NCH = GL / 8, NI = (NCH + 255) / 256;
+    asm volatile("" : "+v"(lt));
     const bf16_t* gf = (const bf16_t*)(p.ws_() + (TR ? WS_GFS : WS_GFP)) + ((size_t)o * 1024 + c) * GL;
     LAS bf16_t* FB = (LAS bf16_t*)(hl + HYH_FB);
+    u32x4 v[NI];
+#pragma unroll
+    for (int i = 0; i < NI; ++i) { int idx = lt + 256 * i; idx = idx < NCH ? idx : NCH - 1; v[i] = *(const u32x4*)(gf + 8 * idx); }
     if (lt < FPAD / 8) *(LAS u32x4*)(FB + 8 * lt) = (u32x4){0u, 0u, 0u, 0u};
-    for (int idx = lt; idx < GL / 8; idx += 256) *(LAS u32x4*)(FB + FPAD + 8 * idx) = *(const u32x4*)(gf + 8 * idx);
+#pragma unroll
+    for (int i = 0; i < NI; ++i) { const int idx = lt + 256 * i; if (idx < NCH) *(LAS u32x4*)(FB + FPAD + 8 * idx) = v[i]; }
 }
 template <int TR>
 __device__ __forceinline__ void hy_items(const DP& p, LAS unsigned char* lds, int l, int vcu) {
@@ -583,7 +637,6 @@
     LAS unsigned char* hl = lds + hf * HYH_SIZE;
     LAS bf16_t* U = (LAS bf16_t*)(hl + HYH_U); const LAS bf16_t* X = (const LAS bf16_t*)(hl + HYH_FB); const LAS float* RED = (const LAS float*)(hl + HYH_RED);
     bf16_t* UT = (bf16_t*)(p.ws_() + WS_UT);
-    const int n = lane & 31, hh = lane >> 5, sbi = n % G::NSB, beta = n / G::NSB, sb = wq * G::NSB + sbi;
     for (int pit = vcu; pit < 512; pit += p.nb) {
         const int c = 2 * pit + hf;
         if (lt < 32) *(LAS u32x4*)(hl + HYH_ZB + 16 * lt) = (u32x4){0u, 0u, 0u, 0u};
@@ -591,10 +644,12 @@
         hy_load_filter<TR>(p, hl, lt, 0, c);
         __syncthreads();
         f32x16 acc[4];
-        hy_conv<TR>(hl, wq, lane, acc);
+#pragma unroll 1
+        for (int rep = 0; rep < HYREP; ++rep) { hy_conv<TR>(hl, wq, lane, acc); asm volatile("" ::: "memory"); }
         __syncthreads();
         hy_load_stream<TR>(p, hl, lt, l, 1, c, false);
         __syncthreads();
+        { int ln = lane; asm volatile("" : "+v"(ln)); const int n = ln & 31, hh = ln >> 5, sbi = n % G::NSB, beta = n / G::NSB, sb = wq * G::NSB + sbi;
 #pragma unroll
         for (int r = 0; r < 4; ++r)
 #pragma unroll
@@ -604,6 +659,7 @@
                 u32x2 w; w.x = cvt_pk_bf16(bflo(xv.x) * acc[r][4 * qd], bfhi(xv.x) * acc[r][4 * qd + 1]); w.y = cvt_pk_bf16(bflo(xv.y) * acc[r][4 * qd + 2], bfhi(xv.y) * acc[r][4 * qd + 3]);
                 *(LAS u32x2*)(U + beta * G::BSE + uphys(t0)) = w;
             }
+        }
         if (lt < 16 * G::B) { const int a = lt & 15, b = lt >> 4; float y = 0.f;
 #pragma unroll
             for (int w = 0; w < 4; ++w) y += RED[(w * 16 + a) * 4 + b];
@@ -617,6 +673,7 @@
         hy_load_stream<TR>(p, hl, lt, l, 2, c, false);
         __syncthreads();
         bf16_t* orow = UT + (size_t)c * TP;
+        { int ln = lane; asm volatile("" : "+v"(ln)); const int n = ln & 31, hh = ln >> 5, sbi = n % G::NSB, beta = n / G::NSB, sb = wq * G::NSB + sbi;
 #pragma unroll
         for (int r = 0; r < 4; ++r)
 #pragma unroll
@@ -626,6 +683,7 @@
                 u32x2 w; w.x = cvt_pk_bf16(bflo(xv.x) * acc[r][4 * qd], bfhi(xv.x) * acc[r][4 * qd + 1]); w.y = cvt_pk_bf16(bflo(xv.y) * acc[r][4 * qd + 2], bfhi(xv.y) * acc[r][4 * qd + 3]);
                 *(u32x2*)(orow + seq_row(G::SQ0 + beta, t0)) = w;
             }
+        }
         if (lt < 16 * G::B) { const int a = lt & 15, b = lt >> 4; float y = 0.f;
 #pragma unroll
             for (int w = 0; w < 4; ++w) y += RED[(w * 16 + a) * 4 + b];
@@ -655,6 +713,59 @@
           *(u32x4*)(mix + (size_t)(t0 + tt) * DM + 1024 + c0 + 8 * c8) = (u32x4){w[0], w[1], w[2], w[3]}; }
         __syncthreads();
     }
+}
+
+#define XB_TMO      128
+#define XB_XCNT(j)  (256  + 64 * (j))
+#define XB_XSUB(j)  (1280 + 64 * (j))
+#define XB_XGEN(j)  (2304 + 64 * (j))
+#define XB_TOP      3328
+#define XB_TOPGEN   3392
+#define XCD_BAR_WORDS 3456
+#define XB_SPIN_CAP (1u << 18)
+__device__ __forceinline__ unsigned xb_ld(unsigned* p)              { return __hip_atomic_load(p, __ATOMIC_RELAXED, __HIP_MEMORY_SCOPE_AGENT); }
+__device__ __forceinline__ unsigned xb_add(unsigned* p, unsigned v) { return __hip_atomic_fetch_add(p, v, __ATOMIC_RELAXED, __HIP_MEMORY_SCOPE_AGENT); }
+__device__ __forceinline__ unsigned xb_xcc_id() { return (unsigned)__builtin_amdgcn_s_getreg((3 << 11) | 20) & 0xFu; }
+#define XB_SPIN(cond, bar) do { unsigned _sp = 0; while (cond) { __builtin_amdgcn_s_sleep(1); \
+    if ((++_sp & 255u) == 0u) { if (xb_ld(&(bar)[XB_TMO])) break; if (_sp > XB_SPIN_CAP) { atomicAdd(&(bar)[XB_TMO], 1u); break; } } } } while (0)
+__device__ __forceinline__ void xcd_barrier_complete(unsigned* bar, unsigned x, unsigned G, unsigned& nloc, unsigned& nx) {
+    unsigned sum, cnt, mine, sp = 0u;
+    for (;;) {
+        sum = 0u; cnt = 0u; mine = 0u;
+#pragma unroll
+        for (unsigned j = 0; j < 16; ++j) { const unsigned c = xb_ld(&bar[XB_XCNT(j)]); sum += c; cnt += (c > 0u) ? 1u : 0u; mine = (j == x) ? c : mine; }
+        if (sum == G) break;
+        __builtin_amdgcn_s_sleep(1);
+        if ((++sp & 255u) == 0u) { if (xb_ld(&bar[XB_TMO])) break; if (sp > XB_SPIN_CAP) { atomicAdd(&bar[XB_TMO], 1u); break; } }
+    }
+    nloc = mine > 0u ? mine : 1u; nx = cnt > 0u ? cnt : 1u;
+}
+__device__ __forceinline__ void xcd_barrier(unsigned* bar, unsigned x, volatile LAS unsigned* st, unsigned G, int tid) {
+    asm volatile("s_waitcnt vmcnt(0)" ::: "memory");
+    __syncthreads();
+    if (tid == 0) {
+        __builtin_amdgcn_s_waitcnt(0);
+        unsigned nloc = st[0], nx = st[1];
+        if (nloc == 0u) { xcd_barrier_complete(bar, x, G, nloc, nx); st[0] = nloc; st[1] = nx; }
+        const unsigned old = xb_add(&bar[XB_XSUB(x)], 1u);
+        const unsigned gen = old / nloc;
+        if (old + 1u == (gen + 1u) * nloc) {
+            __builtin_amdgcn_fence(__ATOMIC_RELEASE, "agent");
+            asm volatile("s_waitcnt vmcnt(0)" ::: "memory");
+            const unsigned og = xb_add(&bar[XB_TOP], 1u);
+            const unsigned tg = og / nx;
+            if (og + 1u == (tg + 1u) * nx) xb_add(&bar[XB_TOPGEN], 1u);
+            else XB_SPIN(xb_ld(&bar[XB_TOPGEN]) == tg, bar);
+            __builtin_amdgcn_fence(__ATOMIC_ACQUIRE, "agent");
+            xb_add(&bar[XB_XGEN(x)], 1u);
+            asm volatile("s_waitcnt vmcnt(0)" ::: "memory");
+        } else {
+            XB_SPIN(xb_ld(&bar[XB_XGEN(x)]) == gen, bar);
+            __builtin_amdgcn_fence(__ATOMIC_ACQUIRE, "agent");
+            asm volatile("s_waitcnt vmcnt(0)" ::: "memory");
+        }
+    }
+    __syncthreads();
 }
 
 constexpr int NPHASES = 17;
@@ -682,14 +793,22 @@
         pg8::Prob p1{(const bf16_t*)(p.ws_() + WS_WIN) + (size_t)1024 * DM, XA, 12, TP / 256};
         pg8::Sched2 S; S.init(p0, p1, DM, G, cbx);
         pg8::EpiStore E{{(bf16_t*)(p.ws_() + WS_P), (bf16_t*)(p.ws_() + WS_UT)}, {1024, TP}};
+#ifndef NOG1
         pg8::gemm_phase<pg8::EpiStore, pg8::Sched2>(p, lds, S, E);
+#endif
+#ifndef NOFG
         __syncthreads(); filter_gen(p, lds, l);
+#endif
     } break;
 #endif
 #if (PHMASK >> 2) & 1
     case 2: {
+#ifndef NOHY
         hyena_phase(p, lds, l);
+#endif
+#ifndef NOPOOL
         pool_window(p);
+#endif
     } break;
 #endif
 #if (PHMASK >> 8) & 1
@@ -697,11 +816,16 @@
 #endif
 #if (PHMASK >> 3) & 1
     case 3: {
-        pg8::Prob p0{XA, (const bf16_t*)(p.ws_() + WS_WOUT), l == 0 ? TP / 256 : TREAL / 256, DM / 256};
+        pg8::Prob p0{XA, (const bf16_t*)(p.ws_() + WS_WOUT), TREAL / 256, DM / 256};
         pg8::Prob p1{XA, XA, 0, 0};
         pg8::Sched2 S; S.init(p0, p1, DM, G, cbx);
         pg8::EpiResid E{p.out_(), (float*)(p.ws_() + WS_TAIL)};
         pg8::gemm_phase<pg8::EpiResid, pg8::Sched2>(p, lds, S, E);
+        if (l == 0) {
+            pg8::SchedSplit S2{XA, (const bf16_t*)(p.ws_() + WS_WOUT), DM / 256, 8, 256, DM, G, cbx};
+            pg8::EpiResidAtomic E2{(float*)(p.ws_() + WS_TAIL)};
+            pg8::gemm_phase<pg8::EpiResidAtomic, pg8::SchedSplit>(p, lds, S2, E2);
+        }
     } break;
 #endif
 #if (PHMASK >> 4) & 1
@@ -718,11 +842,16 @@
 #endif
 #if (PHMASK >> 6) & 1
     case 6: {
-        pg8::Prob p0{(const bf16_t*)(p.ws_() + WS_HID), (const bf16_t*)(p.ws_() + WS_WDN), l == 0 ? TP / 256 : TREAL / 256, DM / 256};
+        pg8::Prob p0{(const bf16_t*)(p.ws_() + WS_HID), (const bf16_t*)(p.ws_() + WS_WDN), TREAL / 256, DM / 256};
         pg8::Prob p1{XA, XA, 0, 0};
         pg8::Sched2 S; S.init(p0, p1, DFF, G, cbx);
         pg8::EpiResid E{p.out_(), (float*)(p.ws_() + WS_TAIL)};
         pg8::gemm_phase<pg8::EpiResid, pg8::Sched2>(p, lds, S, E);
+        if (l == 0) {
+            pg8::SchedSplit S2{(const bf16_t*)(p.ws_() + WS_HID), (const bf16_t*)(p.ws_() + WS_WDN), DM / 256, 11, 512, DFF, G, cbx};
+            pg8::EpiResidAtomic E2{(float*)(p.ws_() + WS_TAIL)};
+            pg8::gemm_phase<pg8::EpiResidAtomic, pg8::SchedSplit>(p, lds, S2, E2);
+        }
     } break;
 #endif
 #if (PHMASK >> 7) & 1
@@ -739,8 +868,16 @@
     extern __shared__ __attribute__((aligned(16))) unsigned char lds_raw[];
     LAS unsigned char* lds = (LAS unsigned char*)lds_raw;
     cg::grid_group grid = cg::this_grid();
+    volatile LAS unsigned* xst = (volatile LAS unsigned*)(lds + (LDS_BYTES - 16));
+    if (threadIdx.x == 0) { xst[0] = 0u; xst[1] = 0u; }
+    __syncthreads();
+    unsigned* xbar = (unsigned*)(pk.ws + WS_BAR);
+    const unsigned xcc = xb_xcc_id();
+    if (threadIdx.x == 0) (void)xb_add(&xbar[XB_XCNT(xcc)], 1u);
+    const int wave_s = __builtin_amdgcn_readfirstlane(threadIdx.x >> 6);
     for (int ph = ph_lo; ph < ph_hi; ++ph) {
-        { kseg_t ks = (kseg_t)__builtin_amdgcn_kernarg_segment_ptr(); int t = threadIdx.x, b = blockIdx.x, n = gridDim.x;
+        { kseg_t ks = (kseg_t)__builtin_amdgcn_kernarg_segment_ptr(); unsigned z0 = 0u; asm volatile("" : "+s"(z0));
+          int t = wave_s * 64 + (int)__builtin_amdgcn_mbcnt_hi(~0u, __builtin_amdgcn_mbcnt_lo(~0u, z0)), b = blockIdx.x, n = gridDim.x;
           asm volatile("" : "+s"(ks), "+v"(t), "+s"(b), "+s"(n));
           p.ks = ks; p.tid = t; p.bid = b; p.nb = n; }
         run_phase(p, lds, ph);
@@ -748,7 +885,10 @@
         { const int j2 = (ph - 1) % 8, kk = (ph == 0) ? 0 : (j2 < 2 ? j2 + 1 : (j2 == 2 ? 8 : j2));
           if (((REPMASK >> kk) & 1) && ph != 16) { grid.sync(); run_phase(p, lds, ph); } }
 #endif
-        if (ph + 1 < ph_hi) grid.sync();
+        if (ph + 1 < ph_hi) {
+            if (ph == ph_lo) grid.sync();
+            else xcd_barrier(xbar, xcc, xst, gridDim.x, p.tid);
+        }
     }
 }
 
@@ -770,6 +910,7 @@
     for (int i = 0; i < 24; ++i) p.in[i] = (const float*)d_in[i];
     p.out = (float*)d_out; p.ws = (unsigned char*)d_ws;
 #if MEGA
+    (void)hipMemsetAsync((char*)d_ws + WS_BAR, 0, 16384, stream);
     int lo = 0, hi = NPHASES;
     void* args[] = {&p, &lo, &hi};
     hipError_t e = hipLaunchCooperativeKernel((const void*)mega_fwd, dim3(grid), dim3(NTHREADS), args, LDS_BYTES, stream);
```
